# Performance work log

Hardware: AMD Instinct MI355X
Metric: run time of the kernel (lower is better)

## Reference

```python
"""Two layers of a hybrid diffusion / flow-matching backbone over latent grid tokens with an un-noised context prefix.

Inputs:
  x      (BATCH, SEQ, D_MODEL)      noisy latent tokens, flattened grid (row = t // GRID_W, col = t % GRID_W)
  c      (BATCH, D_MODEL)           per-sample conditioning vector (timestep + pooled condition)
  ctx    (BATCH, CTX_LEN, D_MODEL)  context tokens (no grid, no position)
  c_ctx  (D_MODEL,)                 learned constant modulation vector for context tokens
  per-layer parameters stacked on a leading DEPTH axis.
Output:
  latent stream (BATCH, SEQ, D_MODEL).

Each layer: [RMSNorm -> adaLN shift/scale -> single combined input projection -> parallel head groups
(A: Hyena order-2 bidirectional long convolution | B: 2-D neighbourhood attention + all context keys |
C: bidirectional RG-LRU continuing from the context scan state) -> concat -> output projection ->
RMSNorm -> adaLN gate -> residual], then [RMSNorm -> adaLN -> SwiGLU -> RMSNorm -> gate -> residual].
Context tokens use the same weights, are modulated by c_ctx and read only context tokens.
"""
import math
import jax
import jax.numpy as jnp
from jax import lax
import numpy as np

D_MODEL = 1024
BATCH = 2
SEQ = 16384
DEPTH = 2

GRID_W = 64
CTX_LEN = 256

HY_WIDTH = D_MODEL // 4
NA_HEAD_DIM = 64
NA_WIDTH = D_MODEL // 2
NA_HEADS = NA_WIDTH // NA_HEAD_DIM
LRU_WIDTH = D_MODEL // 4
LRU_BLOCKS = 4
MIX_WIDTH = HY_WIDTH + NA_WIDTH + LRU_WIDTH
IN_WIDTH = 3 * HY_WIDTH + 3 * NA_WIDTH + 2 * LRU_WIDTH

HY_ORDER = 2
HY_SHORT_CONV = 3
HY_BANDS = 16
HY_EMB = 2 * HY_BANDS + 1
HY_FILTER_HIDDEN = 64
HY_FAST_DECAY = 0.3
HY_SLOW_DECAY = 1.5
HY_DECAY_TARGET = 1e-2

NA_WIN_ROWS = 8
NA_WIN_COLS = 16
NA_COL_BLOCK = 16
NA_KEY_COLS = 32

LRU_CONV = 4
LRU_C = 8.0

D_FF = -(-8 * D_MODEL // (3 * 256)) * 256
RMS_EPS = 1e-6
NEG_INF = -1e30


def rmsnorm(x, g):
    xf = x.astype(jnp.float32)
    y = xf * lax.rsqrt(jnp.mean(xf * xf, axis=-1, keepdims=True) + RMS_EPS)
    return (y * g.astype(jnp.float32)).astype(x.dtype)


def modulation(cond, w, b):
    m = jax.nn.silu(cond) @ w + b
    return jnp.split(m, 6, axis=-1)


def conv_centred(x, w, b):
    K = w.shape[0]
    L = x.shape[1]
    pl = K // 2
    pr = K - 1 - pl
    xp = jnp.pad(x, ((0, 0), (pl, pr), (0, 0)))
    y = b
    for k in range(K):
        y = y + w[k] * xp[:, k:k + L]
    return y


def hyena_filters(L, f_w1, f_b1, f_w2, f_b2, f_w3, f_freq):
    t = jnp.arange(L, dtype=jnp.float32) / L
    bands = jnp.arange(1, HY_BANDS + 1, dtype=jnp.float32)
    ang = 2.0 * math.pi * t[:, None] * bands[None, :]
    z = jnp.concatenate([t[:, None], jnp.cos(ang), jnp.sin(ang)], axis=-1)
    h = jnp.sin(f_freq[0] * (z @ f_w1 + f_b1))
    h = jnp.sin(f_freq[1] * (h @ f_w2 + f_b2))
    k = (h @ f_w3).astype(jnp.float32).reshape(L, HY_ORDER, 2, HY_WIDTH)
    deltas = jnp.abs(jnp.linspace(math.log(HY_DECAY_TARGET) / HY_FAST_DECAY,
                                  math.log(HY_DECAY_TARGET) / HY_SLOW_DECAY,
                                  HY_WIDTH, dtype=jnp.float32))
    k = k * jnp.exp(-t[:, None, None, None] * deltas)
    kf = k[:, :, 0]
    kb = k[:, :, 1]
    k_circ = jnp.concatenate([kf, jnp.zeros_like(kf[:1]), kb[:0:-1]], axis=0)
    k_circ = k_circ / jnp.sum(jnp.abs(k_circ), axis=0, keepdims=True)
    return jnp.fft.rfft(k_circ, axis=0)


def fft_conv(u, k_f):
    L = u.shape[1]
    U = jnp.fft.rfft(u, n=2 * L, axis=1)
    return jnp.fft.irfft(U * k_f[None], n=2 * L, axis=1)[:, :L]


def hyena_mixer(p, conv_w, conv_b, filt, hy_bias):
    L = p.shape[1]
    u = conv_centred(p, conv_w, conv_b).astype(jnp.float32)
    v, x1, x2 = jnp.split(u, 3, axis=-1)
    k_f = hyena_filters(L, *filt)
    z = v
    for n, gate in enumerate((x1, x2)):
        z = gate * (fft_conv(z, k_f[:, n]) + hy_bias[n].astype(jnp.float32) * z)
    return z


def na_static(grid_w):
    n_cb = grid_w // NA_COL_BLOCK
    qc = np.arange(grid_w).reshape(n_cb, NA_COL_BLOCK)
    kc0 = np.clip(np.arange(n_cb) * NA_COL_BLOCK - NA_WIN_COLS // 2, 0, grid_w - NA_KEY_COLS)
    kc = kc0[:, None] + np.arange(NA_KEY_COLS)[None, :]
    start = np.clip(qc - NA_WIN_COLS // 2, 0, grid_w - NA_WIN_COLS)
    valid = (kc[:, None, :] >= start[:, :, None]) & (kc[:, None, :] < start[:, :, None] + NA_WIN_COLS)
    dc = np.clip(kc[:, None, :] - qc[:, :, None], -(NA_WIN_COLS - 1), NA_WIN_COLS - 1) + NA_WIN_COLS - 1
    return kc, valid, dc


def na_latent(q, k, v, k_ctx, v_ctx, rpb, rows):
    B, L, H, dh = q.shape
    kr = min(NA_WIN_ROWS, rows)
    kc, valid, dc = na_static(GRID_W)
    n_cb = kc.shape[0]
    n_loc = kr * NA_KEY_COLS
    scale = dh ** -0.5
    valid = jnp.asarray(valid)[:, :, None, :]
    qg = q.reshape(B, rows, n_cb, NA_COL_BLOCK, H, dh).transpose(1, 0, 4, 2, 3, 5)
    kg = k.reshape(B, rows, GRID_W, H, dh).transpose(0, 3, 1, 2, 4)
    vg = v.reshape(B, rows, GRID_W, H, dh).transpose(0, 3, 1, 2, 4)
    kcx = k_ctx.transpose(0, 2, 1, 3)
    vcx = v_ctx.transpose(0, 2, 1, 3)

    def row_step(args):
        q_r, r = args
        rs = jnp.clip(r - kr // 2, 0, rows - kr)
        k_blk = lax.dynamic_slice_in_dim(kg, rs, kr, axis=2)[:, :, :, kc]
        v_blk = lax.dynamic_slice_in_dim(vg, rs, kr, axis=2)[:, :, :, kc]
        s_loc = jnp.einsum('bhnqd,bhrnkd->bhnqrk', q_r, k_blk).astype(jnp.float32) * scale
        dr = rs + jnp.arange(kr) - r + NA_WIN_ROWS - 1
        bias = rpb[:, dr][:, :, dc].transpose(0, 2, 3, 1, 4)
        s_loc = jnp.where(valid, s_loc + bias[None].astype(jnp.float32), NEG_INF)
        s_ctx = jnp.einsum('bhnqd,bhcd->bhnqc', q_r, kcx).astype(jnp.float32) * scale
        s = jnp.concatenate([s_loc.reshape(B, H, n_cb, NA_COL_BLOCK, n_loc), s_ctx], axis=-1)
        p = jax.nn.softmax(s, axis=-1)
        p_loc = p[..., :n_loc].reshape(B, H, n_cb, NA_COL_BLOCK, kr, NA_KEY_COLS).astype(v.dtype)
        p_ctx = p[..., n_loc:].astype(v.dtype)
        return (jnp.einsum('bhnqrk,bhrnkd->bhnqd', p_loc, v_blk)
                + jnp.einsum('bhnqc,bhcd->bhnqd', p_ctx, vcx))

    o = lax.map(row_step, (qg, jnp.arange(rows)))
    return o.transpose(1, 0, 3, 4, 2, 5).reshape(B, L, H * dh)


def attn_ctx(q, k, v):
    B, Lc, H, dh = q.shape
    s = jnp.einsum('bqhd,bkhd->bhqk', q, k).astype(jnp.float32) * (dh ** -0.5)
    p = jax.nn.softmax(s, axis=-1).astype(v.dtype)
    return jnp.einsum('bhqk,bkhd->bqhd', p, v).reshape(B, Lc, H * dh)


def linear_scan(a, b, h0, reverse):
    idx = -1 if reverse else 0
    b = b.at[:, idx].add(a[:, idx] * h0)

    def combine(e1, e2):
        a1, b1 = e1
        a2, b2 = e2
        return a1 * a2, a2 * b1 + b2

    _, h = lax.associative_scan(combine, (a, b), reverse=reverse, axis=1)
    return h


def rglru_coeffs(u, wa, ba, wi, bi, lam):
    B, L, C = u.shape
    ub = u.reshape(B, L, LRU_BLOCKS, C // LRU_BLOCKS)
    r = jax.nn.sigmoid(jnp.einsum('blnc,ncd->blnd', ub, wa.astype(jnp.float32)).reshape(B, L, C) + ba)
    i = jax.nn.sigmoid(jnp.einsum('blnc,ncd->blnd', ub, wi.astype(jnp.float32)).reshape(B, L, C) + bi)
    log_a = -LRU_C * r * jax.nn.softplus(-lam.astype(jnp.float32))
    a = jnp.exp(log_a)
    b = jnp.sqrt(-jnp.expm1(2.0 * log_a)) * (i * u)
    return a, b


def lru_mixer(p, pc, conv_w, conv_b, wa, ba, wi, bi, lam, with_ctx_out):
    xr, xg = jnp.split(p, 2, axis=-1)
    xr_c, xg_c = jnp.split(pc, 2, axis=-1)
    u = conv_centred(xr, conv_w, conv_b).astype(jnp.float32)
    u_c = conv_centred(xr_c, conv_w, conv_b).astype(jnp.float32)
    h_lat = 0.0
    h_ctx = 0.0
    for d, rev in enumerate((False, True)):
        a_c, b_c = rglru_coeffs(u_c, wa[d], ba[d], wi[d], bi[d], lam[d])
        hc = linear_scan(a_c, b_c, jnp.zeros_like(b_c[:, 0]), rev)
        h_end = hc[:, 0] if rev else hc[:, -1]
        a_l, b_l = rglru_coeffs(u, wa[d], ba[d], wi[d], bi[d], lam[d])
        h_lat = h_lat + linear_scan(a_l, b_l, h_end, rev)
        h_ctx = h_ctx + hc
    y = (h_lat * jax.nn.gelu(xg.astype(jnp.float32))).astype(p.dtype)
    if not with_ctx_out:
        return y, None
    yc = (h_ctx * jax.nn.gelu(xg_c.astype(jnp.float32))).astype(p.dtype)
    return y, yc


def mixer(h, hc, rows, with_ctx_out, w_in, w_out, hy_conv_w, hy_conv_b, hy_filt, hy_bias, na_rpb, lru_params):
    B, L, _ = h.shape
    Lc = hc.shape[1]
    s1 = 3 * HY_WIDTH
    s2 = s1 + 3 * NA_WIDTH
    p = h @ w_in
    pc = hc @ w_in
    y_hy = hyena_mixer(p[..., :s1], hy_conv_w, hy_conv_b, hy_filt, hy_bias).astype(h.dtype)
    qkv = p[..., s1:s2].reshape(B, L, 3, NA_HEADS, NA_HEAD_DIM)
    qkv_c = pc[..., s1:s2].reshape(B, Lc, 3, NA_HEADS, NA_HEAD_DIM)
    y_na = na_latent(qkv[:, :, 0], qkv[:, :, 1], qkv[:, :, 2], qkv_c[:, :, 1], qkv_c[:, :, 2], na_rpb, rows)
    y_lru, yc_lru = lru_mixer(p[..., s2:], pc[..., s2:], *lru_params, with_ctx_out)
    y = jnp.concatenate([y_hy, y_na, y_lru], axis=-1) @ w_out
    if not with_ctx_out:
        return y, None
    yc_hy = hyena_mixer(pc[..., :s1], hy_conv_w, hy_conv_b, hy_filt, hy_bias).astype(hc.dtype)
    yc_na = attn_ctx(qkv_c[:, :, 0], qkv_c[:, :, 1], qkv_c[:, :, 2])
    yc = jnp.concatenate([yc_hy, yc_na, yc_lru], axis=-1) @ w_out
    return y, yc


def swiglu(h, w_gu, w_down):
    g, u = jnp.split(h @ w_gu, 2, axis=-1)
    return (jax.nn.silu(g) * u) @ w_down


def setup_inputs(seed: int = 0) -> dict:
    key = jax.random.key(seed)
    ks = jax.random.split(key, 32)
    f32 = jnp.float32
    D = D_MODEL
    blk = LRU_WIDTH // LRU_BLOCKS

    def nrm(i, shape, scale):
        return scale * jax.random.normal(ks[i], shape, f32)

    a8 = jax.random.uniform(ks[28], (DEPTH, 2, LRU_WIDTH), f32, 0.9, 0.999)
    a_base = a8 ** (1.0 / LRU_C)
    lru_lam = jnp.log(a_base) - jnp.log1p(-a_base)
    return {
        'x': nrm(0, (BATCH, SEQ, D), 1.0),
        'c': nrm(1, (BATCH, D), 1.0),
        'ctx': nrm(2, (BATCH, CTX_LEN, D), 1.0),
        'c_ctx': nrm(3, (D,), 1.0),
        'ada_w': nrm(4, (DEPTH, D, 6 * D), D ** -0.5),
        'ada_b': nrm(5, (DEPTH, 6 * D), 0.02),
        'g_mix_pre': 1.0 + nrm(6, (DEPTH, D), 0.02),
        'g_mix_post': 1.0 + nrm(7, (DEPTH, D), 0.02),
        'g_ffn_pre': 1.0 + nrm(8, (DEPTH, D), 0.02),
        'g_ffn_post': 1.0 + nrm(9, (DEPTH, D), 0.02),
        'w_in': nrm(10, (DEPTH, D, IN_WIDTH), D ** -0.5),
        'w_out': nrm(11, (DEPTH, MIX_WIDTH, D), MIX_WIDTH ** -0.5),
        'hy_conv_w': nrm(12, (DEPTH, HY_SHORT_CONV, 3 * HY_WIDTH), HY_SHORT_CONV ** -0.5),
        'hy_conv_b': nrm(13, (DEPTH, 3 * HY_WIDTH), 0.02),
        'hy_f_w1': nrm(14, (DEPTH, HY_EMB, HY_FILTER_HIDDEN), HY_EMB ** -0.5),
        'hy_f_b1': nrm(15, (DEPTH, HY_FILTER_HIDDEN), 0.02),
        'hy_f_w2': nrm(16, (DEPTH, HY_FILTER_HIDDEN, HY_FILTER_HIDDEN), HY_FILTER_HIDDEN ** -0.5),
        'hy_f_b2': nrm(17, (DEPTH, HY_FILTER_HIDDEN), 0.02),
        'hy_f_w3': nrm(18, (DEPTH, HY_FILTER_HIDDEN, HY_ORDER * 2 * HY_WIDTH), HY_FILTER_HIDDEN ** -0.5),
        'hy_f_freq': 1.0 + nrm(19, (DEPTH, 2, HY_FILTER_HIDDEN), 0.1),
        'hy_bias': nrm(20, (DEPTH, HY_ORDER, HY_WIDTH), 1.0),
        'na_rpb': nrm(21, (DEPTH, NA_HEADS, 2 * NA_WIN_ROWS - 1, 2 * NA_WIN_COLS - 1), 0.02),
        'lru_conv_w': nrm(22, (DEPTH, LRU_CONV, LRU_WIDTH), LRU_CONV ** -0.5),
        'lru_conv_b': nrm(23, (DEPTH, LRU_WIDTH), 0.02),
        'lru_wa': nrm(24, (DEPTH, 2, LRU_BLOCKS, blk, blk), blk ** -0.5),
        'lru_ba': nrm(25, (DEPTH, 2, LRU_WIDTH), 0.02),
        'lru_wi': nrm(26, (DEPTH, 2, LRU_BLOCKS, blk, blk), blk ** -0.5),
        'lru_bi': nrm(27, (DEPTH, 2, LRU_WIDTH), 0.02),
        'lru_lam': lru_lam,
        'ffn_w_gu': nrm(29, (DEPTH, D, 2 * D_FF), D ** -0.5),
        'ffn_w_down': nrm(30, (DEPTH, D_FF, D), D_FF ** -0.5),
    }


def reference(x, c, ctx, c_ctx, ada_w, ada_b, g_mix_pre, g_mix_post, g_ffn_pre, g_ffn_post,
              w_in, w_out, hy_conv_w, hy_conv_b, hy_f_w1, hy_f_b1, hy_f_w2, hy_f_b2, hy_f_w3,
              hy_f_freq, hy_bias, na_rpb, lru_conv_w, lru_conv_b, lru_wa, lru_ba, lru_wi, lru_bi,
              lru_lam, ffn_w_gu, ffn_w_down):
    rows = x.shape[1] // GRID_W
    xc = ctx
    for l in range(DEPTH):
        with_ctx_out = l < DEPTH - 1
        sh_m, sc_m, gt_m, sh_f, sc_f, gt_f = [t[:, None, :] for t in modulation(c, ada_w[l], ada_b[l])]
        csh_m, csc_m, cgt_m, csh_f, csc_f, cgt_f = modulation(c_ctx, ada_w[l], ada_b[l])

        h = rmsnorm(x, g_mix_pre[l]) * (1.0 + sc_m) + sh_m
        hc = rmsnorm(xc, g_mix_pre[l]) * (1.0 + csc_m) + csh_m
        hy_filt = (hy_f_w1[l], hy_f_b1[l], hy_f_w2[l], hy_f_b2[l], hy_f_w3[l], hy_f_freq[l])
        lru_params = (lru_conv_w[l], lru_conv_b[l], lru_wa[l], lru_ba[l], lru_wi[l], lru_bi[l], lru_lam[l])
        y, yc = mixer(h, hc, rows, with_ctx_out, w_in[l], w_out[l], hy_conv_w[l], hy_conv_b[l],
                      hy_filt, hy_bias[l], na_rpb[l], lru_params)
        x = x + gt_m * rmsnorm(y, g_mix_post[l])

        h = rmsnorm(x, g_ffn_pre[l]) * (1.0 + sc_f) + sh_f
        x = x + gt_f * rmsnorm(swiglu(h, ffn_w_gu[l], ffn_w_down[l]), g_ffn_post[l])

        if with_ctx_out:
            xc = xc + cgt_m * rmsnorm(yc, g_mix_post[l])
            hc = rmsnorm(xc, g_ffn_pre[l]) * (1.0 + csc_f) + csh_f
            xc = xc + cgt_f * rmsnorm(swiglu(hc, ffn_w_gu[l], ffn_w_down[l]), g_ffn_post[l])
    return x
```

## Files before the change

### kernel.hip

```cpp
#include <hip/hip_runtime.h>
#include <cstdio>
#include <cstdint>
#include <cmath>

#define LAS __attribute__((address_space(3)))
typedef unsigned short bf16_t;
typedef short bf16x8 __attribute__((ext_vector_type(8)));
typedef float f32x4 __attribute__((ext_vector_type(4)));
typedef float f32x2 __attribute__((ext_vector_type(2)));
typedef unsigned u32x4 __attribute__((ext_vector_type(4)));
typedef unsigned u32x2 __attribute__((ext_vector_type(2)));

constexpr int D = 1024, NB = 2, SEQ = 16384, DEPTH = 2, GRIDW = 64, GROWS = 256, CTXL = 256;
constexpr int NLAT = NB * SEQ, NCTX = NB * CTXL, MT = NLAT + NCTX;
constexpr int HYW = 256, NAW = 512, NHEAD = 8, DH = 64, LRW = 256, INW = 2816, DFF = 2816;
constexpr int NPTV = 1280;
constexpr int NQKL = 1536;
constexpr int FPOS = SEQ + CTXL;

constexpr size_t MiB = 1u << 20;
constexpr size_t WS_CTL = 0;
constexpr size_t WS_WIN = 1 * MiB, WS_WOUT = 12 * MiB, WS_WGU = 16 * MiB, WS_WDN = 38 * MiB;
constexpr size_t WS_MOD = 49 * MiB;
constexpr size_t WS_XC = 50 * MiB;
constexpr size_t WS_H2 = 52 * MiB;
constexpr size_t WS_KN = 61 * MiB;
constexpr size_t WS_H = 64 * MiB;
constexpr size_t WS_Y = 129 * MiB;
constexpr size_t WS_PTV = 194 * MiB;
constexpr size_t WS_QKL = WS_PTV + (size_t)NPTV * MT * 2;
constexpr size_t WS_ACT = WS_PTV;
constexpr size_t WS_YMIX = 373 * MiB;
constexpr size_t WS_KF = 438 * MiB;
constexpr size_t WS_KFC = 502 * MiB;
constexpr size_t WS_AGG = 504 * MiB;
constexpr size_t WS_LW = 62 * MiB;
constexpr size_t WS_YHT = 470 * MiB;
constexpr size_t WS_END = 508 * MiB;
constexpr size_t WS_HF = WS_H, WS_HR = WS_H + (size_t)MT * LRW * 4;
constexpr size_t WS_Z1 = WS_Y;
static_assert(WS_QKL + (size_t)MT * NQKL * 2 <= WS_YMIX && WS_ACT + (size_t)MT * DFF * 2 <= WS_YMIX, "ws map");
static_assert(WS_HR + (size_t)MT * LRW * 4 <= WS_Y && WS_Z1 + (size_t)256 * 2 * SEQ * 4 <= WS_PTV, "ws map");

__device__ __forceinline__ int opaque_i(int v) { asm volatile("" : "+v"(v)); return v; }
__device__ __forceinline__ unsigned f2bf(float f) { unsigned u = __float_as_uint(f); return (u + 0x7fffu + ((u >> 16) & 1u)) >> 16; }
__device__ __forceinline__ unsigned pk2(float lo, float hi) { return f2bf(lo) | (f2bf(hi) << 16); }
__device__ __forceinline__ float bf2f(unsigned h) { return __uint_as_float(h << 16); }
__device__ __forceinline__ float wave_sum(float v) {
#pragma unroll
    for (int o = 1; o < 64; o <<= 1) v += __shfl_xor(v, o);
    return v;
}
__device__ __forceinline__ float wave_max(float v) {
#pragma unroll
    for (int o = 1; o < 64; o <<= 1) v = fmaxf(v, __shfl_xor(v, o));
    return v;
}
__device__ __forceinline__ float silu_f(float g) { return g * __builtin_amdgcn_rcpf(1.0f + __builtin_amdgcn_exp2f(-1.44269504089f * g)); }
__device__ __forceinline__ float sigmoid_f(float g) { return 1.0f / (1.0f + expf(-g)); }
__device__ __forceinline__ float gelu_tanh(float x) { const float u = 0.7978845608028654f * (x + 0.044715f * x * x * x); return 0.5f * x * (1.0f + tanhf(u)); }

namespace pg8 {
constexpr int BM = 256, BK = 64, HALF = 128, HTB = HALF * BK * 2, STAGE_BYTES = 8 * HTB;
#ifndef MK_WGM
#define MK_WGM 8
#endif
constexpr int WGM = MK_WGM;
__host__ __device__ __forceinline__ int lds_byte(int r, int c) { const int st = (r >> 4) * 2 + (c >> 5), rr = r & 15, cc = c & 31, ob = rr * 64 + cc * 2; return st * 1024 + (ob ^ (((ob >> 9) & 1) << 5)); }
__host__ __device__ __forceinline__ void stage_rc(int b, int& R, int& C) { const int st = b / 1024, sb = b % 1024, swz = sb ^ (((sb >> 9) & 1) << 5); R = (st >> 1) * 16 + swz / 64; C = (st & 1) * 32 + (swz % 64) / 2; }
__host__ __device__ __forceinline__ int perm32(int rho) { const int n = rho >> 4, i = rho & 15; return 8 * (i >> 2) + 4 * n + (i & 3); }

struct GSeg { const bf16_t* A; const bf16_t* B; bf16_t* C; int nM, nN, ldc, epi; };
struct GPhase { GSeg s0, s1; int n0, total, K, pad; };
struct Unit { const char* a; const char* b; bf16_t* C; int ldc, epi, pm, pn; };

struct Sched {
    GPhase ph; int G, c;
    __device__ __forceinline__ bool next(int i, Unit& u) const {
        const long L = (long)i * G + c; if (L >= ph.total) return false;
        int wgid = (int)L; { const int nwg = ph.total, q = nwg / 8, r = nwg % 8, xcd = wgid % 8, off = wgid / 8; wgid = (xcd < r ? xcd * (q + 1) : r * (q + 1) + (xcd - r) * q) + off; }
        const bool first = wgid < ph.n0; if (!first) wgid -= ph.n0;
        const bf16_t* A = first ? ph.s0.A : ph.s1.A; const bf16_t* B = first ? ph.s0.B : ph.s1.B; bf16_t* C = first ? ph.s0.C : ph.s1.C;
        const int nM = first ? ph.s0.nM : ph.s1.nM, nN = first ? ph.s0.nN : ph.s1.nN;
        u.ldc = first ? ph.s0.ldc : ph.s1.ldc; u.epi = first ? ph.s0.epi : ph.s1.epi; u.C = C;
        const int nig = WGM * nN, gid = wgid / nig, fm = gid * WGM, gsz = (nM - fm) < WGM ? (nM - fm) : WGM;
        u.pm = fm + ((wgid % nig) % gsz); u.pn = (wgid % nig) / gsz;
        u.a = (const char*)A + (size_t)u.pm * BM * ph.K * 2; u.b = (const char*)B + (size_t)u.pn * BM * ph.K * 2;
        return true;
    }
};

__device__ __forceinline__ unsigned cvt_pk_bf16(float lo, float hi) { unsigned r; asm volatile("v_cvt_pk_bf16_f32 %0, %1, %2" : "=v"(r) : "v"(lo), "v"(hi)); return r; }

struct Epi {
    __device__ __forceinline__ void operator()(const f32x4 (&acc)[2][2][4][2], const Unit& u, int wr, int wc, int fr, int fq) const {
        const int row0 = u.pm * BM + wr * 64 + fr;
        if (u.epi == 0) {
            const int col0 = u.pn * BM + wc * 32 + 8 * fq;
#pragma unroll
            for (int ai = 0; ai < 2; ++ai)
#pragma unroll
                for (int m = 0; m < 4; ++m) { bf16_t* rowp = u.C + (size_t)(row0 + ai * HALF + m * 16) * u.ldc + col0;
#pragma unroll
                    for (int bj = 0; bj < 2; ++bj) { const f32x4 v0 = acc[ai][bj][m][0], v1 = acc[ai][bj][m][1];
                        u32x4 w; w.x = cvt_pk_bf16(v0[0], v0[1]); w.y = cvt_pk_bf16(v0[2], v0[3]); w.z = cvt_pk_bf16(v1[0], v1[1]); w.w = cvt_pk_bf16(v1[2], v1[3]);
                        *(u32x4*)(rowp + bj * HALF) = w; } }
        } else {
            const int col0 = u.pn * HALF + wc * 32 + 8 * fq;
#pragma unroll
            for (int ai = 0; ai < 2; ++ai)
#pragma unroll
                for (int m = 0; m < 4; ++m) { bf16_t* rowp = u.C + (size_t)(row0 + ai * HALF + m * 16) * u.ldc + col0;
                    const f32x4 g0 = acc[ai][0][m][0], g1 = acc[ai][0][m][1], u0 = acc[ai][1][m][0], u1 = acc[ai][1][m][1];
                    u32x4 w; w.x = cvt_pk_bf16(silu_f(g0[0]) * u0[0], silu_f(g0[1]) * u0[1]); w.y = cvt_pk_bf16(silu_f(g0[2]) * u0[2], silu_f(g0[3]) * u0[3]);
                    w.z = cvt_pk_bf16(silu_f(g1[0]) * u1[0], silu_f(g1[1]) * u1[1]); w.w = cvt_pk_bf16(silu_f(g1[2]) * u1[2], silu_f(g1[3]) * u1[3]);
                    *(u32x4*)rowp = w; }
        }
    }
};

__device__ __forceinline__ void gemm_phase(LAS unsigned char* lds, const Sched& S, const Epi& E) {
    const int tid = opaque_i(threadIdx.x), wid = __builtin_amdgcn_readfirstlane(tid >> 6), lane = tid & 63, wr = wid >> 2, wc = wid & 3, fr = lane & 15, fq = lane >> 4;
    const int K = S.ph.K, nt = K / BK;
    unsigned voffA[2], voffB[2];
#pragma unroll
    for (int i = 0; i < 2; ++i) { int R, C; stage_rc(tid * 16 + i * 8192, R, C); const int Rb = (R & ~31) + perm32(R & 31);
        voffA[i] = (unsigned)(R * K + C) * 2u; voffB[i] = (unsigned)(Rb * K + C) * 2u; }
    const size_t kstep = (size_t)(BK * 2);
    const size_t hstep = (size_t)HALF * K * 2;
    const unsigned ldsw = (unsigned)wid * 1024u;
    const int aoff = lds_byte(wr * 64 + fr, fq * 8), boff = lds_byte(wc * 32 + fr, fq * 8);
#define PG8_SA(b, h) (((b) * 2 + (h)) * HTB)
#define PG8_SB(b, h) ((4 + (b) * 2 + (h)) * HTB)
#define PG8_STAGE(bufoff, gbase, voff) do { _Pragma("unroll") for (int _i = 0; _i < 2; ++_i) \
        __builtin_amdgcn_global_load_lds((const unsigned*)((const char*)(gbase) + (voff)[_i]), (LAS unsigned*)(lds + (bufoff) + ldsw + _i * 8192), 16, 0, 0); } while (0)
#define PG8_LDA(dst, b, h) do { _Pragma("unroll") for (int m = 0; m < 4; ++m) _Pragma("unroll") for (int k = 0; k < 2; ++k) dst[m][k] = *(const LAS bf16x8*)(lds + PG8_SA(b, h) + aoff + m * 2048 + k * 1024); } while (0)
#define PG8_LDB(dst, b, h) do { _Pragma("unroll") for (int n = 0; n < 2; ++n) _Pragma("unroll") for (int k = 0; k < 2; ++k) dst[n][k] = *(const LAS bf16x8*)(lds + PG8_SB(b, h) + boff + n * 2048 + k * 1024); } while (0)
#define PG8_MMA(ai, bj, At, Bt) do { __builtin_amdgcn_s_setprio(1); _Pragma("unroll") for (int m = 0; m < 4; ++m) _Pragma("unroll") for (int n = 0; n < 2; ++n) _Pragma("unroll") for (int k = 0; k < 2; ++k) \
        acc[ai][bj][m][n] = __builtin_amdgcn_mfma_f32_16x16x32_bf16(Bt[n][k], At[m][k], acc[ai][bj][m][n], 0, 0, 0); __builtin_amdgcn_s_setprio(0); } while (0)
#define PG8_WAIT_V(n) asm volatile("s_waitcnt vmcnt(" #n ")" ::: "memory")
#define PG8_WAIT_L(n) asm volatile("s_waitcnt lgkmcnt(" #n ")" ::: "memory")
#define PG8_BAR __builtin_amdgcn_s_barrier()
#define PG8_SCHED __builtin_amdgcn_sched_barrier(0)
    Unit cur, nxt; int ui = 0;
    if (!S.next(0, cur)) return;
    f32x4 acc[2][2][4][2];
#pragma unroll
    for (int a = 0; a < 2; ++a)
#pragma unroll
        for (int b = 0; b < 2; ++b)
#pragma unroll
            for (int m = 0; m < 4; ++m)
#pragma unroll
                for (int n = 0; n < 2; ++n) acc[a][b][m][n] = (f32x4){0.f, 0.f, 0.f, 0.f};
    bf16x8 At[4][2], B0[2][2], B1[2][2];
    const char* cA = cur.a; const char* cB = cur.b;
    PG8_STAGE(PG8_SB(0, 0), cB, voffB); PG8_STAGE(PG8_SB(0, 1), cB + hstep, voffB); PG8_STAGE(PG8_SA(0, 0), cA, voffA); PG8_STAGE(PG8_SA(0, 1), cA + hstep, voffA);
    if (wr == 1) PG8_BAR;
    PG8_WAIT_V(2); PG8_BAR;
    PG8_STAGE(PG8_SB(1, 0), cB + kstep, voffB); PG8_STAGE(PG8_SA(1, 0), cA + kstep, voffA); PG8_STAGE(PG8_SB(1, 1), cB + hstep + kstep, voffB);
    PG8_WAIT_V(6); PG8_BAR;
    for (;;) {
        const bool has_next = S.next(ui + 1, nxt);
        const char* nA = has_next ? nxt.a : cA; const char* nB = has_next ? nxt.b : cB;
        for (int t = 0; t < nt; t += 2) {
            const bool last = (t == nt - 2);
            const char* a1 = cA + (size_t)(t + 1) * kstep;
            const char* a2 = last ? nA : cA + (size_t)(t + 2) * kstep; const char* b2 = last ? nB : cB + (size_t)(t + 2) * kstep;
            const char* a3 = a2 + kstep; const char* b3 = b2 + kstep;
            PG8_LDB(B0, 0, 0); PG8_LDB(B1, 0, 1); PG8_SCHED; PG8_LDA(At, 0, 0); PG8_STAGE(PG8_SA(1, 1), a1 + hstep, voffA);
            PG8_WAIT_V(8); PG8_WAIT_L(0); PG8_BAR; PG8_MMA(0, 0, At, B0); PG8_MMA(0, 1, At, B1); PG8_BAR; PG8_SCHED;
            PG8_LDA(At, 0, 1); PG8_STAGE(PG8_SB(0, 0), b2, voffB); PG8_STAGE(PG8_SB(0, 1), b2 + hstep, voffB); PG8_STAGE(PG8_SA(0, 0), a2, voffA);
            PG8_WAIT_V(8); PG8_WAIT_L(0); PG8_BAR; PG8_MMA(1, 0, At, B0); PG8_MMA(1, 1, At, B1); PG8_BAR; PG8_SCHED;
            PG8_LDB(B0, 1, 0); PG8_LDB(B1, 1, 1); PG8_SCHED; PG8_LDA(At, 1, 0); PG8_STAGE(PG8_SA(0, 1), a2 + hstep, voffA);
            PG8_WAIT_V(8); PG8_WAIT_L(0); PG8_BAR; PG8_MMA(0, 0, At, B0); PG8_MMA(0, 1, At, B1); PG8_BAR; PG8_SCHED;
            PG8_LDA(At, 1, 1); PG8_STAGE(PG8_SB(1, 0), b3, voffB); PG8_STAGE(PG8_SB(1, 1), b3 + hstep, voffB); PG8_STAGE(PG8_SA(1, 0), a3, voffA);
            PG8_WAIT_V(8); PG8_WAIT_L(0); PG8_BAR; PG8_MMA(1, 0, At, B0); PG8_MMA(1, 1, At, B1); PG8_BAR; PG8_SCHED;
        }
        if (wr == 0) PG8_BAR;
        E(acc, cur, wr, wc, fr, fq);
        if (!has_next) break;
#pragma unroll
        for (int a = 0; a < 2; ++a)
#pragma unroll
            for (int b = 0; b < 2; ++b)
#pragma unroll
                for (int m = 0; m < 4; ++m)
#pragma unroll
                    for (int n = 0; n < 2; ++n) acc[a][b][m][n] = (f32x4){0.f, 0.f, 0.f, 0.f};
        cur = nxt; cA = nA; cB = nB; ++ui;
        if (wr == 1) PG8_BAR;
    }
    PG8_WAIT_V(0);
    PG8_BAR;
#undef PG8_SA
#undef PG8_SB
#undef PG8_STAGE
#undef PG8_LDA
#undef PG8_LDB
#undef PG8_MMA
#undef PG8_WAIT_V
#undef PG8_WAIT_L
#undef PG8_BAR
#undef PG8_SCHED
}
}
__device__ __forceinline__ int wrowmap(int kind, int n0) {
    if (kind == 0) { if (n0 < 768) return n0; if (n0 < 1792) return 1280 + (n0 - 768); if (n0 < 2304) return 768 + (n0 - 1792); return n0; }
    if (kind == 2) { if (n0 < DFF) return 256 * (n0 / 128) + (n0 % 128); const int m = n0 - DFF; return 256 * (m / 128) + 128 + (m % 128); }
    return n0;
}
__device__ __forceinline__ void transpose_item(const float* W, int K, int N, bf16_t* WT, int kind, LAS float* scr, int item, int lane) {
    const int nblk = N / 32, kb = item / nblk, nb = item % nblk, k0 = 64 * kb, n0 = 32 * nb, r0 = wrowmap(kind, n0);
    float wv[32];
#pragma unroll
    for (int i = 0; i < 32; ++i) { const int kk = 2 * i + (lane >> 5); wv[i] = W[(size_t)(k0 + kk) * N + n0 + (lane & 31)]; }
#pragma unroll
    for (int i = 0; i < 32; ++i) { const int kk = 2 * i + (lane >> 5); scr[kk * 33 + (lane & 31)] = wv[i]; }
    asm volatile("s_waitcnt lgkmcnt(0)" ::: "memory");
    const int c = lane & 7;
#pragma unroll
    for (int j = 0; j < 4; ++j) { const int n = (lane >> 3) + 8 * j; const LAS float* s = scr + (8 * c) * 33 + n;
        u32x4 o; o.x = pk2(s[0 * 33], s[1 * 33]); o.y = pk2(s[2 * 33], s[3 * 33]); o.z = pk2(s[4 * 33], s[5 * 33]); o.w = pk2(s[6 * 33], s[7 * 33]);
        *(u32x4*)(WT + (size_t)(r0 + n) * K + k0 + 8 * c) = o; }
    asm volatile("s_waitcnt lgkmcnt(0)" ::: "memory");
}
constexpr int WI_IN = (D / 64) * (INW / 32), WI_OUT = (D / 64) * (D / 32), WI_GU = (D / 64) * (2 * DFF / 32), WI_DN = (DFF / 64) * (D / 32), WI_LAYER = WI_IN + WI_OUT + WI_GU + WI_DN;
__device__ __forceinline__ void wconv_item(int it, const float* w_in, const float* w_out, const float* w_gu, const float* w_dn, unsigned char* ws, LAS float* scr, int lane) {
    const int l = it / WI_LAYER; int r = it % WI_LAYER;
    if (r < WI_IN) { transpose_item(w_in + (size_t)l * D * INW, D, INW, (bf16_t*)(ws + WS_WIN) + (size_t)l * INW * D, 0, scr, r, lane); return; } r -= WI_IN;
    if (r < WI_OUT) { transpose_item(w_out + (size_t)l * D * D, D, D, (bf16_t*)(ws + WS_WOUT) + (size_t)l * D * D, 1, scr, r, lane); return; } r -= WI_OUT;
    if (r < WI_GU) { transpose_item(w_gu + (size_t)l * D * 2 * DFF, D, 2 * DFF, (bf16_t*)(ws + WS_WGU) + (size_t)l * 2 * DFF * D, 2, scr, r, lane); return; } r -= WI_GU;
    transpose_item(w_dn + (size_t)l * DFF * D, DFF, D, (bf16_t*)(ws + WS_WDN) + (size_t)l * D * DFF, 1, scr, r, lane);
}
static __device__ constexpr float C32T[16] = {1.000000000e+00f, 9.807852804e-01f, 9.238795325e-01f, 8.314696123e-01f, 7.071067812e-01f, 5.555702330e-01f, 3.826834324e-01f, 1.950903220e-01f, 0.0f, -1.950903220e-01f, -3.826834324e-01f, -5.555702330e-01f, -7.071067812e-01f, -8.314696123e-01f, -9.238795325e-01f, -9.807852804e-01f};
static __device__ constexpr float S32T[16] = {0.000000000e+00f, 1.950903220e-01f, 3.826834324e-01f, 5.555702330e-01f, 7.071067812e-01f, 8.314696123e-01f, 9.238795325e-01f, 9.807852804e-01f, 1.000000000e+00f, 9.807852804e-01f, 9.238795325e-01f, 8.314696123e-01f, 7.071067812e-01f, 5.555702330e-01f, 3.826834324e-01f, 1.950903220e-01f};
static __device__ constexpr float C64T[32] = {1.000000000e+00f, 9.951847267e-01f, 9.807852804e-01f, 9.569403357e-01f, 9.238795325e-01f, 8.819212643e-01f, 8.314696123e-01f, 7.730104534e-01f, 7.071067812e-01f, 6.343932842e-01f, 5.555702330e-01f, 4.713967368e-01f, 3.826834324e-01f, 2.902846773e-01f, 1.950903220e-01f, 9.801714033e-02f, 0.0f, -9.801714033e-02f, -1.950903220e-01f, -2.902846773e-01f, -3.826834324e-01f, -4.713967368e-01f, -5.555702330e-01f, -6.343932842e-01f, -7.071067812e-01f, -7.730104534e-01f, -8.314696123e-01f, -8.819212643e-01f, -9.238795325e-01f, -9.569403357e-01f, -9.807852804e-01f, -9.951847267e-01f};
static __device__ constexpr float S64T[32] = {0.000000000e+00f, 9.801714033e-02f, 1.950903220e-01f, 2.902846773e-01f, 3.826834324e-01f, 4.713967368e-01f, 5.555702330e-01f, 6.343932842e-01f, 7.071067812e-01f, 7.730104534e-01f, 8.314696123e-01f, 8.819212643e-01f, 9.238795325e-01f, 9.569403357e-01f, 9.807852804e-01f, 9.951847267e-01f, 1.000000000e+00f, 9.951847267e-01f, 9.807852804e-01f, 9.569403357e-01f, 9.238795325e-01f, 8.819212643e-01f, 8.314696123e-01f, 7.730104534e-01f, 7.071067812e-01f, 6.343932842e-01f, 5.555702330e-01f, 4.713967368e-01f, 3.826834324e-01f, 2.902846773e-01f, 1.950903220e-01f, 9.801714033e-02f};

namespace fft {
constexpr int L = SEQ, N2 = 2 * SEQ;
constexpr int XSLOTS = 17904;
constexpr int LDS_X_BYTES = XSLOTS * 8;
constexpr int LDS_RED = LDS_X_BYTES;
typedef LAS f32x2* xptr;
typedef unsigned spec_t;
__device__ __forceinline__ unsigned pack_h2(float lo, float hi) { typedef _Float16 h2v __attribute__((ext_vector_type(2))); const h2v v = {(_Float16)lo, (_Float16)hi}; return __builtin_bit_cast(unsigned, v); }
__device__ __forceinline__ f32x2 unpack_h2(unsigned w) { typedef _Float16 h2v __attribute__((ext_vector_type(2))); const h2v v = __builtin_bit_cast(h2v, w); return (f32x2){(float)v.x, (float)v.y}; }
__device__ __forceinline__ f32x2 cmul(f32x2 a, f32x2 b) { return (f32x2){a.x * b.x - a.y * b.y, a.x * b.y + a.y * b.x}; }
__device__ __forceinline__ f32x2 cmulc(f32x2 a, f32x2 b) { return (f32x2){a.x * b.x + a.y * b.y, a.y * b.x - a.x * b.y}; }
__device__ __forceinline__ f32x2 expi(float x) { float s, c; sincospif(x, &s, &c); return (f32x2){c, s}; }
constexpr __host__ __device__ int bitrev(int j, int R) { int r = 0; for (int b = 1; b < R; b <<= 1) { r = (r << 1) | (j & 1); j >>= 1; } return r; }

template <int R, int S, bool INV> struct Stage {
    static __device__ __forceinline__ void run(f32x2 (&a)[R]) {
#pragma unroll
        for (int base = 0; base < R; base += 2 * S)
#pragma unroll
            for (int k = 0; k < S; ++k) {
                const int i0 = base + k, i1 = i0 + S, ti = k * (16 / S);
                const f32x2 u = a[i0], v = a[i1]; a[i0] = u + v; const f32x2 d = u - v;
                if (ti == 0) a[i1] = d;
                else if (ti == 8) a[i1] = INV ? (f32x2){-d.y, d.x} : (f32x2){d.y, -d.x};
                else { const float c = C32T[ti], s = S32T[ti]; a[i1] = INV ? (f32x2){d.x * c - d.y * s, d.x * s + d.y * c} : (f32x2){d.x * c + d.y * s, d.y * c - d.x * s}; }
            }
        if constexpr (S > 1) Stage<R, S / 2, INV>::run(a);
    }
};
template <int R, bool INV> __device__ __forceinline__ void dft(f32x2 (&a)[R]) {
    Stage<R, R / 2, INV>::run(a);
    f32x2 t[R];
#pragma unroll
    for (int j = 0; j < R; ++j) t[j] = a[bitrev(j, R)];
#pragma unroll
    for (int j = 0; j < R; ++j) a[j] = t[j];
}
template <int R, bool CONJ> __device__ __forceinline__ void twiddle(f32x2 (&a)[R], f32x2 w) {
    f32x2 tw[R]; tw[0] = (f32x2){1.f, 0.f}; tw[1] = w;
#pragma unroll
    for (int j = 2; j < R; ++j) tw[j] = cmul(tw[j >> 1], tw[j - (j >> 1)]);
#pragma unroll
    for (int j = 1; j < R; ++j) a[j] = CONJ ? cmulc(a[j], tw[j]) : cmul(a[j], tw[j]);
}
__device__ __forceinline__ void bar() { __syncthreads(); }
__device__ __forceinline__ int opaque(int v) { return opaque_i(v); }

__device__ __forceinline__ void fwd12(xptr X, int tid) {
    f32x2 a[32];
    { const int p0 = tid + (tid >> 4);
#pragma unroll
      for (int q = 0; q < 32; ++q) a[q] = X[p0 + 560 * q];
      dft<32, false>(a); twiddle<32, false>(a, expi(-(float)opaque(tid) * (1.0f / 8192.0f)));
#pragma unroll
      for (int q = 0; q < 32; ++q) X[p0 + 560 * q] = a[q]; }
    bar();
    { const int blk = tid >> 4, np = tid & 15, p0 = 560 * blk + np;
#pragma unroll
      for (int q = 0; q < 32; ++q) a[q] = X[p0 + 17 * q];
      dft<32, false>(a); twiddle<32, false>(a, expi(-(float)opaque(np) * (1.0f / 256.0f)));
#pragma unroll
      for (int q = 0; q < 32; ++q) X[p0 + 17 * q] = a[q]; }
    bar();
}
__device__ __forceinline__ void inv21(xptr X, int tid, f32x2 (&a)[32]) {
    { const int blk = tid >> 4, np = tid & 15, p0 = 560 * blk + np;
#pragma unroll
      for (int q = 0; q < 32; ++q) a[q] = X[p0 + 17 * q];
      twiddle<32, true>(a, expi(-(float)opaque(np) * (1.0f / 256.0f))); dft<32, true>(a);
#pragma unroll
      for (int q = 0; q < 32; ++q) X[p0 + 17 * q] = a[q]; }
    bar();
    { const int p0 = tid + (tid >> 4);
#pragma unroll
      for (int q = 0; q < 32; ++q) a[q] = X[p0 + 560 * q];
      twiddle<32, true>(a, expi(-(float)opaque(tid) * (1.0f / 8192.0f))); dft<32, true>(a); }
}
template <int MODE> __device__ __forceinline__ void pass3(xptr X, int tid, spec_t* G, float scale) {
    u32x2 kv[2][8];
    if (MODE == 1) {
#pragma unroll
        for (int gi = 0; gi < 2; ++gi)
#pragma unroll
            for (int j2 = 0; j2 < 8; ++j2) kv[gi][j2] = *(const u32x2*)(G + j2 * 2048 + 2 * (tid + 512 * gi));
    }
#pragma unroll
    for (int gi = 0; gi < 2; ++gi) {
        const int g = tid + 512 * gi, p0 = 17 * g + 16 * (g >> 5);
        f32x2 a[16];
#pragma unroll
        for (int q = 0; q < 16; ++q) a[q] = X[p0 + q];
        dft<16, false>(a);
        if (MODE == 0) {
#pragma unroll
            for (int j = 0; j < 16; j += 2) { u32x2 o; o.x = pack_h2(a[j].x * scale, a[j].y * scale); o.y = pack_h2(a[j + 1].x * scale, a[j + 1].y * scale); *(u32x2*)(G + (j >> 1) * 2048 + 2 * g) = o; }
        } else {
#pragma unroll
            for (int j = 0; j < 16; j += 2) { const u32x2 k2 = kv[gi][j >> 1]; a[j] = cmul(a[j], unpack_h2(k2.x)); a[j + 1] = cmul(a[j + 1], unpack_h2(k2.y)); }
            dft<16, true>(a);
#pragma unroll
            for (int q = 0; q < 16; ++q) X[p0 + q] = a[q];
        }
        asm volatile("" ::: "memory");
    }
    if (MODE == 1) bar();
}
__device__ __forceinline__ f32x2 wN(f32x2 base, int q) { return cmul(base, (f32x2){C64T[q], -S64T[q]}); }

__device__ __forceinline__ void filter_unit(LAS unsigned char* lds, const bf16_t* kf, const bf16_t* kb, spec_t* KFo) {
    xptr X = (xptr)lds; LAS float* red = (LAS float*)(lds + LDS_RED);
    const int tid = opaque_i(threadIdx.x), p0 = tid + (tid >> 4);
    const f32x2 base = expi(-(float)tid * (1.0f / 16384.0f));
    float nrm = 0.f;
    {   float fv[32], bv[32];
#pragma unroll
        for (int q = 0; q < 32; ++q) { const int n = tid + 512 * q; fv[q] = bf2f(kf[n]); bv[q] = bf2f(kb[n >= 1 ? L - n : 0]); }
#pragma unroll
        for (int q = 0; q < 32; ++q) { const int n = tid + 512 * q; const float f = fv[q], b = n >= 1 ? bv[q] : 0.f; nrm += fabsf(f) + fabsf(b); X[p0 + 560 * q] = (f32x2){f + b, 0.f}; } }
    nrm = wave_sum(nrm); if ((tid & 63) == 0) red[tid >> 6] = nrm;
    bar();
    float tot = 0.f;
#pragma unroll
    for (int i = 0; i < 8; ++i) tot += red[i];
    const float scale = 1.0f / tot;
    fwd12(X, tid); pass3<0>(X, tid, KFo, scale);
    bar();
    asm volatile("" ::: "memory");
    {   float fv[32], bv[32];
        const int tq = opaque(tid);
#pragma unroll
        for (int q = 0; q < 32; ++q) { const int n = tq + 512 * q; fv[q] = bf2f(kf[n]); bv[q] = bf2f(kb[n >= 1 ? L - n : 0]); }
#pragma unroll
        for (int q = 0; q < 32; ++q) { const int n = tq + 512 * q; const float d = fv[q] - (n >= 1 ? bv[q] : 0.f); const f32x2 w = wN(base, q); X[p0 + 560 * q] = (f32x2){d * w.x, d * w.y}; } }
    bar();
    fwd12(X, tid); pass3<0>(X, tid, KFo + L, scale);
    bar();
}

__device__ __forceinline__ void stage_row(LAS unsigned char* lds, const bf16_t* row, int tid_) {
    const int tid = opaque(tid_), wv = __builtin_amdgcn_readfirstlane(tid >> 6), lane = tid & 63;
#pragma unroll
    for (int it = 0; it < 8; ++it) { const int e = (it * 8 + wv) * 64 + lane, b = e >> 11, ck = e & 2047;
        __builtin_amdgcn_global_load_lds((const unsigned*)(row + (size_t)b * SEQ + 8 * ck), (LAS unsigned*)(lds + (it * 8 + wv) * 1024), 16, 0, 0); }
}
__device__ __forceinline__ f32x2 conv3_lds(const LAS bf16_t* S, int n, float w0, float w1, float w2, float wb) {
    const int nm = n > 0 ? n - 1 : 0, np = n + 1 < SEQ ? n + 1 : SEQ - 1; const float wm = n > 0 ? w0 : 0.f, wp = n + 1 < SEQ ? w2 : 0.f;
    const float a0 = wb + w1 * bf2f(S[n]) + wm * bf2f(S[nm]) + wp * bf2f(S[np]);
    const float a1 = wb + w1 * bf2f(S[SEQ + n]) + wm * bf2f(S[SEQ + nm]) + wp * bf2f(S[SEQ + np]);
    return (f32x2){a0, a1};
}
__device__ __forceinline__ void hyena_unit(LAS unsigned char* lds, int c, const bf16_t* PTV, const spec_t* KFc, size_t ostride, const float* cw, const float* cb, const float* hbias,
                                           unsigned* Zs, unsigned* Rs, bf16_t* YMIX, int pm = 0) {
    xptr X = (xptr)lds;
    const int tid = opaque_i(threadIdx.x), p0 = tid + (tid >> 4);
#ifdef MK_HY_EXTRA
    for (int xr_ = 0; xr_ < MK_HY_EXTRA; ++xr_) {
        f32x2 dmy[32];
        bar(); fwd12(X, tid); pass3<1>(X, tid, KFc, 1.f); inv21(X, tid, dmy);
#pragma unroll
        for (int q = 0; q < 32; ++q) asm volatile("" :: "v"(dmy[q].x), "v"(dmy[q].y));
        bar();
    }
#endif
    f32x2 a[32];
    { const float w0 = cw[c], w1 = cw[768 + c], w2 = cw[1536 + c], wb = cb[c];
      bar(); stage_row(lds, PTV + (size_t)c * MT, tid); bar();
      const int t0 = opaque(tid);
#pragma unroll
      for (int q0 = 0; q0 < 32; q0 += 8) {
#pragma unroll
          for (int q = q0; q < q0 + 8; ++q) a[q] = conv3_lds((const LAS bf16_t*)lds, t0 + 512 * q, w0, w1, w2, wb);
          asm volatile("" ::: "memory"); }
      bar(); }
#pragma unroll 1
    for (int order = 0; order < 2; ++order) {
        const spec_t* Ke = KFc + (size_t)order * ostride; const spec_t* Ko = Ke + L;
        { const int t1 = opaque(tid);
#pragma unroll
          for (int q = 0; q < 32; ++q) { const unsigned zp = pg8::cvt_pk_bf16(a[q].x, a[q].y); Zs[t1 + 512 * q] = zp; X[p0 + 560 * q] = (f32x2){bf2f(zp & 0xffffu), bf2f(zp >> 16)}; } }
        bar();
#ifdef MK_HY_PM
        if (!(pm & 2))
#endif
        { fwd12(X, tid); pass3<1>(X, tid, const_cast<spec_t*>(Ke), 1.f); inv21(X, tid, a); }
        { const int t2 = opaque(tid);
#pragma unroll
          for (int q = 0; q < 32; ++q) Rs[t2 + 512 * q] = pg8::cvt_pk_bf16(a[q].x, a[q].y); }
        asm volatile("" ::: "memory");
        const int t3 = opaque(tid); const f32x2 base1 = expi(-(float)t3 * (1.0f / 16384.0f));
#pragma unroll
        for (int q = 0; q < 32; ++q) { const unsigned zp = Zs[t3 + 512 * q]; a[q] = (f32x2){bf2f(zp & 0xffffu), bf2f(zp >> 16)}; }
#pragma unroll
        for (int q = 0; q < 32; ++q) X[p0 + 560 * q] = cmul(a[q], wN(base1, q));
        bar();
#ifdef MK_HY_PM
        if (!(pm & 2))
#endif
        { fwd12(X, tid); pass3<1>(X, tid, const_cast<spec_t*>(Ko), 1.f); inv21(X, tid, a); }
        const int grow = (order == 0 ? 256 : 512) + c;
        const float g0 = cw[grow], g1 = cw[768 + grow], g2 = cw[1536 + grow], gb = cb[grow], hb = hbias[order * 256 + c];
        { const int t4 = opaque(tid); const f32x2 base2 = expi(-(float)t4 * (1.0f / 16384.0f));
#pragma unroll
          for (int q0 = 0; q0 < 32; q0 += 16) { unsigned r1p[16];
#pragma unroll
              for (int q = 0; q < 16; ++q) r1p[q] = Rs[t4 + 512 * (q0 + q)];
#pragma unroll
              for (int q = 0; q < 16; ++q) a[q0 + q] = (f32x2){bf2f(r1p[q] & 0xffffu), bf2f(r1p[q] >> 16)} + cmulc(a[q0 + q], wN(base2, q0 + q));
              asm volatile("" ::: "memory"); } }
        bar();
        stage_row(lds, PTV + (size_t)grow * MT, tid);
        bar();
        { const int t5 = opaque(tid);
#pragma unroll
          for (int q0 = 0; q0 < 32; q0 += 16) { unsigned zqp[16];
#pragma unroll
              for (int q = 0; q < 16; ++q) zqp[q] = Zs[t5 + 512 * (q0 + q)];
#pragma unroll
              for (int q = 0; q < 16; ++q) { const f32x2 gt = conv3_lds((const LAS bf16_t*)lds, t5 + 512 * (q0 + q), g0, g1, g2, gb);
                  a[q0 + q] = (f32x2){gt.x * (a[q0 + q].x * (1.0f / (float)N2) + hb * bf2f(zqp[q] & 0xffffu)), gt.y * (a[q0 + q].y * (1.0f / (float)N2) + hb * bf2f(zqp[q] >> 16))}; }
              asm volatile("" ::: "memory"); } }
        bar();
    }
    { bf16_t* yp = YMIX + (size_t)c * MT + tid;
#pragma unroll
      for (int q = 0; q < 32; ++q) { const unsigned pw_ = pg8::cvt_pk_bf16(a[q].x, a[q].y); yp[0] = (bf16_t)(pw_ & 0xffffu); yp[SEQ] = (bf16_t)(pw_ >> 16); yp += 512; asm volatile("" : "+v"(yp)); } }
}
}

constexpr int MK_LDS_BYTES = 147456;
static_assert(fft::LDS_RED + 64 <= MK_LDS_BYTES, "LDS map");
namespace lru {
constexpr int TC = 64, NCH = 260, NSU = 130;
constexpr int RS = 264, RSB = RS * 2;
constexpr int XR_OFF = 0, XR_BYTES = (TC + 3) * RSB;
constexpr int XG_OFF = XR_OFF + XR_BYTES;
constexpr int HY_OFF = XG_OFF + TC * RSB;
constexpr int CW_OFF = HY_OFF + TC * RSB;
constexpr int CAR_OFF = CW_OFF + 5 * 1024;
constexpr int U_OFF = CAR_OFF + 4 * 1024;
constexpr int LDS_END = U_OFF + TC * RSB;
static_assert(LDS_END <= 147456 - 64 && (U_OFF % 16) == 0 && (XG_OFF % 16) == 0 && (HY_OFF % 16) == 0 && (CW_OFF % 16) == 0, "lru LDS map");
constexpr float LOG2E = 1.4426950408889634f;
struct Params {
    const bf16_t* QKL; const bf16_t* LW;
    const float *cw, *cb, *ba, *bi, *lam;
    f32x2* AGG;
    bf16_t* YMIX;
};
__device__ __forceinline__ int chunk_row0(int b, int k) { return k < 4 ? NLAT + b * CTXL + 64 * k : b * SEQ + 64 * (k - 4); }
__device__ __forceinline__ float fsig(float x) { return __builtin_amdgcn_rcpf(1.0f + __builtin_amdgcn_exp2f(-LOG2E * x)); }

struct LaneConst { int ch[2]; };
struct DirConst { bf16x8 Bf[2][2][2]; float ba[2], bi[2], sp2[2]; };
__device__ __forceinline__ void load_dir(const Params& P, int dir, int n, int hf, int l15, int kg, const LaneConst& lc, DirConst& dc) {
#pragma unroll
    for (int ty = 0; ty < 2; ++ty)
#pragma unroll
        for (int cc = 0; cc < 2; ++cc)
#pragma unroll
            for (int ks = 0; ks < 2; ++ks) dc.Bf[ty][cc][ks] = *(const bf16x8*)(P.LW + ((((size_t)dir * 4 + n) * 2 + ty) * 64 + 32 * hf + 16 * cc + l15) * 64 + 32 * ks + 8 * kg);
#pragma unroll
    for (int cc = 0; cc < 2; ++cc) { dc.ba[cc] = P.ba[dir * 256 + lc.ch[cc]]; dc.bi[cc] = P.bi[dir * 256 + lc.ch[cc]]; dc.sp2[cc] = -8.0f * LOG2E * log1pf(expf(-P.lam[dir * 256 + lc.ch[cc]])); }
}
template <bool FINAL, int DIR>
__device__ __forceinline__ void tile_dir(LAS unsigned char* lds, const LaneConst& lc, const DirConst& dc, int n, int lane, int ss, LAS bf16_t* Hs, float (&car)[2], float (&Pm)[2], float (&Qm)[2]) {
    const int l15 = lane & 15, kg = lane >> 4;
    const LAS bf16_t* UU = (const LAS bf16_t*)(lds + U_OFF);
    bf16x8 Af[2];
#pragma unroll
    for (int ks = 0; ks < 2; ++ks) Af[ks] = *(const LAS bf16x8*)(UU + (16 * ss + l15) * RS + 64 * n + 32 * ks + 8 * kg);
#pragma unroll
    for (int cc = 0; cc < 2; ++cc) {
        f32x4 ar = (f32x4){0.f, 0.f, 0.f, 0.f}, ai = ar;
        ar = __builtin_amdgcn_mfma_f32_16x16x32_bf16(Af[0], dc.Bf[0][cc][0], ar, 0, 0, 0); ar = __builtin_amdgcn_mfma_f32_16x16x32_bf16(Af[1], dc.Bf[0][cc][1], ar, 0, 0, 0);
        ai = __builtin_amdgcn_mfma_f32_16x16x32_bf16(Af[0], dc.Bf[1][cc][0], ai, 0, 0, 0); ai = __builtin_amdgcn_mfma_f32_16x16x32_bf16(Af[1], dc.Bf[1][cc][1], ai, 0, 0, 0);
        const int ch = lc.ch[cc];
        float av[4], bv[4];
#pragma unroll
        for (int rg = 0; rg < 4; ++rg) { const int r = 16 * ss + 4 * kg + rg;
            const float u = bf2f(UU[r * RS + ch]);
            const float rgt = fsig(ar[rg] + dc.ba[cc]), igt = fsig(ai[rg] + dc.bi[cc]);
            const float x2 = rgt * dc.sp2[cc]; const float a = __builtin_amdgcn_exp2f(x2), a2 = a * a;
            av[rg] = a; bv[rg] = __builtin_amdgcn_sqrtf(fmaxf(1.0f - a2, 0.f)) * (igt * u); }
        float Pl = 1.f, Ql = 0.f;
#pragma unroll
        for (int i = 0; i < 4; ++i) { const int rg = DIR == 0 ? i : 3 - i; Ql = av[rg] * Ql + bv[rg]; Pl *= av[rg]; }
        const int pos = DIR == 0 ? kg : 3 - kg;
        { const int src = DIR == 0 ? lane - 16 : lane + 16; const float Pp = __shfl(Pl, src), Qp = __shfl(Ql, src); if (pos >= 1) { Ql = Pl * Qp + Ql; Pl = Pl * Pp; } }
        { const int src = DIR == 0 ? lane - 32 : lane + 32; const float Pp = __shfl(Pl, src), Qp = __shfl(Ql, src); if (pos >= 2) { Ql = Pl * Qp + Ql; Pl = Pl * Pp; } }
        const int lastsrc = DIR == 0 ? l15 + 48 : l15;
        const float Pt = __shfl(Pl, lastsrc), Qt = __shfl(Ql, lastsrc);
        if (FINAL) {
            const int src = DIR == 0 ? lane - 16 : lane + 16; float Pe = __shfl(Pl, src), Qe = __shfl(Ql, src); if (pos == 0) { Pe = 1.f; Qe = 0.f; }
            float h = Pe * car[cc] + Qe;
#pragma unroll
            for (int i = 0; i < 4; ++i) { const int rg = DIR == 0 ? i : 3 - i; h = av[rg] * h + bv[rg]; Hs[(16 * ss + 4 * kg + rg) * RS + ch] = (bf16_t)pg8::cvt_pk_bf16(h, h); }
            car[cc] = Pt * car[cc] + Qt;
        } else { Qm[cc] = Pt * Qm[cc] + Qt; Pm[cc] = Pt * Pm[cc]; }
    }
}
__device__ __forceinline__ void load_chunk(LAS unsigned char* lds, const Params& P, int b, int k, bool with_xg, int tid) {
    const int Ls = k < 4 ? CTXL : SEQ, kk = k < 4 ? k : k - 4, seq0 = k < 4 ? NLAT + b * CTXL : b * SEQ, t0 = 64 * kk - 2;
    {   u32x4 vr[5];
#pragma unroll
        for (int i5 = 0; i5 < 5; ++i5) { const int e = tid + 512 * i5, i = e >> 5, cchunk = e & 31, t = t0 + i;
            vr[i5] = (u32x4){0u, 0u, 0u, 0u};
            if (e < (TC + 3) * 32 && t >= 0 && t < Ls) vr[i5] = *(const u32x4*)(P.QKL + (size_t)(seq0 + t) * NQKL + 1024 + 8 * cchunk); }
#pragma unroll
        for (int i5 = 0; i5 < 5; ++i5) { const int e = tid + 512 * i5, i = e >> 5, cchunk = e & 31; if (e < (TC + 3) * 32) *(LAS u32x4*)(lds + XR_OFF + i * RSB + cchunk * 16) = vr[i5]; }
        asm volatile("" ::: "memory"); }
    if (with_xg) { u32x4 vg[4];
#pragma unroll
        for (int i4 = 0; i4 < 4; ++i4) { const int e = tid + 512 * i4, i = e >> 5, cchunk = e & 31; vg[i4] = *(const u32x4*)(P.QKL + (size_t)(seq0 + 64 * kk + i) * NQKL + 1280 + 8 * cchunk); }
#pragma unroll
        for (int i4 = 0; i4 < 4; ++i4) { const int e = tid + 512 * i4, i = e >> 5, cchunk = e & 31; *(LAS u32x4*)(lds + XG_OFF + i * RSB + cchunk * 16) = vg[i4]; }
    }
}
template <bool FINAL>
__device__ __forceinline__ void super_unit(LAS unsigned char* lds, const Params& P, int su) {
    const int tid = opaque_i(threadIdx.x), lane = tid & 63, wid = tid >> 6, n = wid >> 1, hf = wid & 1, l15 = lane & 15, kg = lane >> 4;
    const bool isctx = su >= 256; const int b = isctx ? (su - 256) >> 2 : su >> 7, s = isctx ? ((su - 256) & 3) >> 1 : 2 + (su & 127), k0 = isctx ? (su - 256) & 3 : 2 * s, nchk = isctx ? 1 : 2;
    LAS float* CW = (LAS float*)(lds + CW_OFF); LAS float* CAR = (LAS float*)(lds + CAR_OFF);
    f32x2* AGG64 = P.AGG; f32x2* AGG128 = P.AGG + (size_t)2 * NCH * 2 * 256;
    __syncthreads();
    for (int e = tid; e < 5 * 256; e += 512) CW[e] = e < 1024 ? P.cw[e] : P.cb[e - 1024];
    if (FINAL) {
        const int dir = tid >> 8, ch = tid & 255;
        const f32x2* a64 = AGG64 + ((size_t)b * NCH * 2 + dir) * 256 + ch;
        const f32x2* a128 = AGG128 + ((size_t)b * NSU * 2 + dir) * 256 + ch;
        const int nc = isctx ? (dir == 0 ? k0 : 3 - k0) : 4;
        const int npos = nc + (isctx ? 0 : (dir == 0 ? s - 2 : 129 - s));
        float h = 0.f;
#pragma unroll 1
        for (int p0 = 0; p0 < 132; p0 += 33) {
            if (p0 >= npos) break;
            f32x2 v[33];
#pragma unroll
            for (int i = 0; i < 33; ++i) { const int p = p0 + i, pc = p < npos ? p : 0;
                const f32x2* src = pc < nc ? a64 + (size_t)(dir == 0 ? pc : 3 - pc) * 512 : a128 + (size_t)(dir == 0 ? 2 + (pc - nc) : 129 - (pc - nc)) * 512;
                v[i] = *src; }
#pragma unroll
            for (int i = 0; i < 33; ++i) { const bool live = p0 + i < npos; h = (live ? v[i].x : 1.f) * h + (live ? v[i].y : 0.f); }
        }
        if (dir == 0) CAR[0 * 512 + ch] = h;
        else if (isctx) CAR[0 * 512 + 256 + ch] = h;
        else { CAR[1 * 512 + 256 + ch] = h; const f32x2 v = AGG64[(((size_t)b * NCH + k0 + 1) * 2 + 1) * 256 + ch]; CAR[0 * 512 + 256 + ch] = v.x * h + v.y; }
    }
    LaneConst lc;
#pragma unroll
    for (int cc = 0; cc < 2; ++cc) lc.ch[cc] = 64 * n + 32 * hf + 16 * cc + l15;
    float car0[2] = {0.f, 0.f};
    float P0m[2][2], Q0m[2][2];
#pragma unroll 1
    for (int j = 0; j < nchk; ++j) {
        const int k = k0 + j, row0 = chunk_row0(b, k);
        if (j > 0) __syncthreads();
#ifdef MK_LRU_XL
        if (!FINAL) for (int xl_ = 0; xl_ < MK_LRU_XL; ++xl_) { load_chunk(lds, P, b, k, FINAL, tid); __syncthreads(); }
#endif
        load_chunk(lds, P, b, k, FINAL, tid);
        __syncthreads();
        {
            const int cg8 = 8 * (tid & 31); const LAS float* CWr = (const LAS float*)(lds + CW_OFF); const LAS bf16_t* XRr = (const LAS bf16_t*)(lds + XR_OFF);
            f32x4 wl[5], wh[5];
#pragma unroll
            for (int kx = 0; kx < 5; ++kx) { wl[kx] = *(const LAS f32x4*)(CWr + kx * 256 + cg8); wh[kx] = *(const LAS f32x4*)(CWr + kx * 256 + cg8 + 4); }
#pragma unroll
            for (int i = 0; i < 4; ++i) { const int tok = (tid >> 5) + 16 * i; f32x4 lo = wl[4], hi = wh[4];
#pragma unroll
                for (int kx = 0; kx < 4; ++kx) { const u32x4 xw = *(const LAS u32x4*)(XRr + (tok + kx) * RS + cg8);
                    lo[0] += wl[kx][0] * bf2f(xw.x & 0xffffu); lo[1] += wl[kx][1] * bf2f(xw.x >> 16); lo[2] += wl[kx][2] * bf2f(xw.y & 0xffffu); lo[3] += wl[kx][3] * bf2f(xw.y >> 16);
                    hi[0] += wh[kx][0] * bf2f(xw.z & 0xffffu); hi[1] += wh[kx][1] * bf2f(xw.z >> 16); hi[2] += wh[kx][2] * bf2f(xw.w & 0xffffu); hi[3] += wh[kx][3] * bf2f(xw.w >> 16); }
                u32x4 pw; pw.x = pg8::cvt_pk_bf16(lo[0], lo[1]); pw.y = pg8::cvt_pk_bf16(lo[2], lo[3]); pw.z = pg8::cvt_pk_bf16(hi[0], hi[1]); pw.w = pg8::cvt_pk_bf16(hi[2], hi[3]);
                *(LAS u32x4*)(lds + U_OFF + tok * RSB + cg8 * 2) = pw; }
        }
        __syncthreads();
        {
            float carF[2], carR[2], PmF[2] = {1.f, 1.f}, QmF[2] = {0.f, 0.f}, PmR[2] = {1.f, 1.f}, QmR[2] = {0.f, 0.f};
            if (FINAL) {
#pragma unroll
                for (int cc = 0; cc < 2; ++cc) { carF[cc] = j == 1 ? car0[cc] : CAR[0 * 256 + lc.ch[cc]]; carR[cc] = CAR[j * 512 + 256 + lc.ch[cc]]; }
            } else { carF[0] = carF[1] = carR[0] = carR[1] = 0.f; }
            LAS bf16_t* H0 = (LAS bf16_t*)(lds + HY_OFF); LAS bf16_t* H1 = (LAS bf16_t*)(lds + XR_OFF);
            {   DirConst dc0, dc1; load_dir(P, 0, n, hf, l15, kg, lc, dc0); load_dir(P, 1, n, hf, l15, kg, lc, dc1);
#ifdef MK_LRU_XS
                if (!FINAL) for (int xs_ = 0; xs_ < MK_LRU_XS; ++xs_) { float c1_[2] = {0.f, 0.f}, c2_[2] = {0.f, 0.f}, p1_[2] = {1.f, 1.f}, q1_[2] = {0.f, 0.f}, p2_[2] = {1.f, 1.f}, q2_[2] = {0.f, 0.f};
#pragma unroll 1
                    for (int sx = 0; sx < 4; ++sx) { tile_dir<false, 0>(lds, lc, dc0, n, lane, sx, H0, c1_, p1_, q1_); tile_dir<false, 1>(lds, lc, dc1, n, lane, 3 - sx, H1, c2_, p2_, q2_); }
                    asm volatile("" :: "v"(p1_[0]), "v"(q1_[0]), "v"(p2_[1]), "v"(q2_[1])); }
#endif
#pragma unroll 1
                for (int sx = 0; sx < 4; ++sx) { tile_dir<FINAL, 0>(lds, lc, dc0, n, lane, sx, H0, carF, PmF, QmF); tile_dir<FINAL, 1>(lds, lc, dc1, n, lane, 3 - sx, H1, carR, PmR, QmR); } }
            if (FINAL) { car0[0] = carF[0]; car0[1] = carF[1]; }
            else {
#pragma unroll
                for (int cc = 0; cc < 2; ++cc) {
                    if (kg == 0) { AGG64[(((size_t)b * NCH + k) * 2 + 0) * 256 + lc.ch[cc]] = (f32x2){PmF[cc], QmF[cc]}; AGG64[(((size_t)b * NCH + k) * 2 + 1) * 256 + lc.ch[cc]] = (f32x2){PmR[cc], QmR[cc]}; }
                    if (j == 0) { P0m[0][cc] = PmF[cc]; Q0m[0][cc] = QmF[cc]; P0m[1][cc] = PmR[cc]; Q0m[1][cc] = QmR[cc]; }
                    else if (kg == 0) {
                        AGG128[(((size_t)b * NSU + s) * 2 + 0) * 256 + lc.ch[cc]] = (f32x2){P0m[0][cc] * PmF[cc], PmF[cc] * Q0m[0][cc] + QmF[cc]};
                        AGG128[(((size_t)b * NSU + s) * 2 + 1) * 256 + lc.ch[cc]] = (f32x2){P0m[1][cc] * PmR[cc], P0m[1][cc] * QmR[cc] + Q0m[1][cc]}; }
                }
            }
        }
        if (FINAL) {
            __syncthreads();
            for (int e = tid; e < TC * 32; e += 512) { const int i = e >> 5, cchunk = e & 31;
                const u32x4 hf4 = *(const LAS u32x4*)(lds + HY_OFF + i * RSB + cchunk * 16), hr4 = *(const LAS u32x4*)(lds + XR_OFF + i * RSB + cchunk * 16), xg4 = *(const LAS u32x4*)(lds + XG_OFF + i * RSB + cchunk * 16);
                u32x4 o;
#pragma unroll
                for (int w2 = 0; w2 < 4; ++w2) { float y2[2];
#pragma unroll
                    for (int hh = 0; hh < 2; ++hh) { const float hs = bf2f(hh ? hf4[w2] >> 16 : hf4[w2] & 0xffffu) + bf2f(hh ? hr4[w2] >> 16 : hr4[w2] & 0xffffu), xg = bf2f(hh ? xg4[w2] >> 16 : xg4[w2] & 0xffffu);
                        y2[hh] = hs * (xg * fsig(1.5957691216057308f * (xg + 0.044715f * xg * xg * xg))); }
                    o[w2] = pg8::cvt_pk_bf16(y2[0], y2[1]); }
                *(u32x4*)(P.YMIX + (size_t)(row0 + i) * D + 768 + 8 * cchunk) = o; }
        }
    }
}
}
namespace na {
constexpr float LOG2E = 1.4426950408889634f, QSCALE = 0.125f * LOG2E;
constexpr int KC_OFF = 0, VC_OFF = 32768;
constexpr int KL_OFF = 0, VL_OFF = 61440, RPB_OFF = 122880;
constexpr int LDS_END = RPB_OFF + 15 * 32 * 4;
static_assert(LDS_END <= 147456, "na LDS map");
struct Params { const bf16_t* QKL; const bf16_t* VT; const float* rpb; bf16_t* YMIX; };

struct RowState { f32x4 o[4]; float m, l; };
template <bool LOCAL>
__device__ __forceinline__ void chunk(LAS unsigned char* lds, RowState& st, const bf16x8 (&Qf)[2], int kbase, int kstride_pair, int vbase, int lane, int cq, int drbase, int kc0) {
    const int l15 = lane & 15, kg = lane >> 4;
    f32x4 S[8];
#pragma unroll
    for (int t = 0; t < 8; ++t) {
        const int krow = LOCAL ? (kbase + (t >> 1) * kstride_pair + (t & 1) * 16 * 128) : (kbase + t * 16 * 128);
        const int ka = krow + l15 * 128;
        const bf16x8 k0 = *(const LAS bf16x8*)(lds + ka + (((0 + kg) ^ (l15 & 7)) << 4));
        const bf16x8 k1 = *(const LAS bf16x8*)(lds + ka + (((4 + kg) ^ (l15 & 7)) << 4));
        f32x4 s = (f32x4){0.f, 0.f, 0.f, 0.f};
        s = __builtin_amdgcn_mfma_f32_16x16x32_bf16(k0, Qf[0], s, 0, 0, 0);
        s = __builtin_amdgcn_mfma_f32_16x16x32_bf16(k1, Qf[1], s, 0, 0, 0);
        S[t] = s;
    }
    int bidx[2][4];
    if (LOCAL) {
        const int start = min(max(cq - 8, 0), GRIDW - 16);
#pragma unroll
        for (int hh = 0; hh < 2; ++hh)
#pragma unroll
            for (int rg = 0; rg < 4; ++rg) { const int kcol = kc0 + 16 * hh + 4 * kg + rg; const bool valid = (kcol >= start) && (kcol < start + 16); bidx[hh][rg] = RPB_OFF + (drbase * 32 + (valid ? kcol - cq + 15 : 31)) * 4; }
    }
    float mx = -3.0e38f;
#pragma unroll
    for (int t = 0; t < 8; ++t) {
        if (LOCAL) {
#pragma unroll
            for (int rg = 0; rg < 4; ++rg) S[t][rg] = __builtin_fmaf(S[t][rg], QSCALE, *(const LAS float*)(lds + bidx[t & 1][rg] + (t >> 1) * 128));
        }
        mx = fmaxf(mx, fmaxf(fmaxf(S[t][0], S[t][1]), fmaxf(S[t][2], S[t][3])));
    }
    if (!LOCAL) mx *= QSCALE;
    mx = fmaxf(mx, __shfl_xor(mx, 16)); mx = fmaxf(mx, __shfl_xor(mx, 32));
    const float mn = fmaxf(st.m, mx), alpha = __builtin_amdgcn_exp2f(st.m - mn);
    st.m = mn; st.l *= alpha;
#pragma unroll
    for (int dt = 0; dt < 4; ++dt) st.o[dt] *= alpha;
    float ls = 0.f;
#pragma unroll
    for (int t = 0; t < 8; ++t)
#pragma unroll
        for (int rg = 0; rg < 4; ++rg) { const float p = __builtin_amdgcn_exp2f(LOCAL ? S[t][rg] - mn : __builtin_fmaf(S[t][rg], QSCALE, -mn)); S[t][rg] = p; ls += p; }
    st.l += ls;
#pragma unroll
    for (int j = 0; j < 4; ++j) {
        u32x4 pw; pw.x = pg8::cvt_pk_bf16(S[2 * j][0], S[2 * j][1]); pw.y = pg8::cvt_pk_bf16(S[2 * j][2], S[2 * j][3]); pw.z = pg8::cvt_pk_bf16(S[2 * j + 1][0], S[2 * j + 1][1]); pw.w = pg8::cvt_pk_bf16(S[2 * j + 1][2], S[2 * j + 1][3]);
        const bf16x8 Pf = __builtin_bit_cast(bf16x8, pw);
        const int vgb = vbase + j * 4096;
#pragma unroll
        for (int dt = 0; dt < 4; ++dt) { const int d = 16 * dt + l15, x = 2 * ((d >> 2) & 3);
            const u32x2 v0 = *(const LAS u32x2*)(lds + vgb + d * 64 + (((0 + kg) ^ x) << 3));
            const u32x2 v1 = *(const LAS u32x2*)(lds + vgb + d * 64 + (((4 + kg) ^ x) << 3));
            const u32x4 vw = (u32x4){v0.x, v0.y, v1.x, v1.y};
            st.o[dt] = __builtin_amdgcn_mfma_f32_16x16x32_bf16(__builtin_bit_cast(bf16x8, vw), Pf, st.o[dt], 0, 0, 0); }
    }
}
__device__ __forceinline__ void glds16(const void* g, LAS unsigned char* l) { __builtin_amdgcn_global_load_lds((const unsigned*)g, (LAS unsigned*)l, 16, 0, 0); }
__device__ __forceinline__ void stage_ctx(LAS unsigned char* lds, const Params& P, int b, int h) {
    const int tids = opaque_i(threadIdx.x), wv = __builtin_amdgcn_readfirstlane(tids >> 6), lane = tids & 63;
#pragma unroll
    for (int it = 0; it < 4; ++it) { const int e = (it * 8 + wv) * 64 + lane, key = e >> 3, c = (e & 7) ^ (key & 7);
        glds16(P.QKL + (size_t)(NLAT + b * CTXL + key) * NQKL + 512 + h * 64 + 8 * c, lds + KC_OFF + (it * 8 + wv) * 1024); }
#pragma unroll
    for (int it = 0; it < 4; ++it) { const int e = (it * 8 + wv) * 64 + lane, g32 = e >> 8, d = (e >> 2) & 63, j8l = (e & 3) ^ ((d >> 2) & 3);
        glds16(P.VT + (size_t)(h * 64 + d) * MT + NLAT + b * CTXL + 32 * g32 + 8 * j8l, lds + VC_OFF + (it * 8 + wv) * 1024); }
}
__device__ __forceinline__ void load_q(const Params& P, int row, int h, int lane, bf16x8 (&Qf)[2]) {
    const bf16_t* qp = P.QKL + (size_t)row * NQKL + h * 64 + 8 * (lane >> 4);
    Qf[0] = *(const bf16x8*)(qp); Qf[1] = *(const bf16x8*)(qp + 32);
}
__device__ __forceinline__ void finish_row(const Params& P, RowState& st, int row, int h, int lane) {
    float l = st.l; l += __shfl_xor(l, 16); l += __shfl_xor(l, 32);
    const float inv = 1.0f / l;
    bf16_t* op = P.YMIX + (size_t)row * D + 256 + h * 64 + 4 * (lane >> 4);
#pragma unroll
    for (int dt = 0; dt < 4; ++dt) { const f32x4 o = st.o[dt] * inv; u32x2 w; w.x = pg8::cvt_pk_bf16(o[0], o[1]); w.y = pg8::cvt_pk_bf16(o[2], o[3]); *(u32x2*)(op + 16 * dt) = w; }
}
__device__ __forceinline__ void init_row(RowState& st) {
#pragma unroll
    for (int dt = 0; dt < 4; ++dt) st.o[dt] = (f32x4){0.f, 0.f, 0.f, 0.f};
    st.m = -1.0e30f; st.l = 0.f;
}
__device__ __forceinline__ void latent_unit(LAS unsigned char* lds, const Params& P, int u, int pm = 0) {
    const int b = u >> 8, h = (u >> 5) & 7, n = (u >> 3) & 3, rr = u & 7, r0 = 32 * rr;
    const int tid = opaque_i(threadIdx.x), lane = tid & 63, w = tid >> 6, l15 = lane & 15;
    const int kc0 = n == 0 ? 0 : (n == 1 ? 8 : (n == 2 ? 24 : 32)), cq = 16 * n + l15;
    __syncthreads();
    stage_ctx(lds, P, b, h);
    __syncthreads();
    RowState st[4]; bf16x8 Qf[2][2];
    load_q(P, b * SEQ + (r0 + w) * GRIDW + cq, h, lane, Qf[0]);
#pragma unroll
    for (int g = 0; g < 4; ++g) { init_row(st[g]);
        load_q(P, b * SEQ + (r0 + 8 * ((g + 1) & 3) + w) * GRIDW + cq, h, lane, Qf[(g + 1) & 1]);
#pragma unroll 1
        for (int cc = 0; cc < 2; ++cc) {
#ifdef MK_NA_PM
            if (pm & 2) continue;
#endif
            chunk<false>(lds, st[g], Qf[g & 1], KC_OFF + cc * 128 * 128, 0, VC_OFF + cc * 4 * 4096, lane, 0, 0, 0); } }
    __syncthreads();
    for (int e = tid; e < 15 * 32; e += 512) { const int dr = e >> 5, dc = e & 31; *(LAS float*)(lds + RPB_OFF + e * 4) = dc < 31 ? P.rpb[(h * 15 + dr) * 31 + dc] * LOG2E : -1.0e30f; }
#pragma unroll
    for (int g = 0; g < 4; ++g) {
        const int rg0 = r0 + 8 * g, lo = max(rg0 - 4, 0), hi = min(rg0 + 10, GROWS - 1), nrows = hi - lo + 1;
        if (g > 0) __syncthreads();
        { const int wv = __builtin_amdgcn_readfirstlane(tid >> 6);
          for (int it = 0; it < nrows / 2; ++it) { const int e = (it * 8 + wv) * 64 + lane, key = e >> 3, kr = key >> 5, col = key & 31, c = (e & 7) ^ (key & 7);
              glds16(P.QKL + (size_t)(b * SEQ + (lo + kr) * GRIDW + kc0 + col) * NQKL + 512 + h * 64 + 8 * c, lds + KL_OFF + (it * 8 + wv) * 1024); }
          for (int it = 0; it < nrows / 2; ++it) { const int e = (it * 8 + wv) * 64 + lane, kr = e >> 8, d = (e >> 2) & 63, j8 = (e & 3) ^ ((d >> 2) & 3);
              glds16(P.VT + (size_t)(h * 64 + d) * MT + b * SEQ + (lo + kr) * GRIDW + kc0 + 8 * j8, lds + VL_OFF + (it * 8 + wv) * 1024); }
          if (nrows & 1) {
              const int it = nrows / 2;
              if (wv < 4) { const int e = (it * 8 + wv) * 64 + lane, key = e >> 3, kr = key >> 5, col = key & 31, c = (e & 7) ^ (key & 7);
                  glds16(P.QKL + (size_t)(b * SEQ + (lo + kr) * GRIDW + kc0 + col) * NQKL + 512 + h * 64 + 8 * c, lds + KL_OFF + (it * 8 + wv) * 1024);
                  const int e2 = e, kr2 = e2 >> 8, d = (e2 >> 2) & 63, j8 = (e2 & 3) ^ ((d >> 2) & 3);
                  glds16(P.VT + (size_t)(h * 64 + d) * MT + b * SEQ + (lo + kr2) * GRIDW + kc0 + 8 * j8, lds + VL_OFF + (it * 8 + wv) * 1024); } } }
        __syncthreads();
        const int r = rg0 + w, rs = min(max(r - 4, 0), GROWS - 8), row = b * SEQ + r * GRIDW + cq;
        if (g < 3) load_q(P, b * SEQ + (r0 + 8 * (g + 1) + w) * GRIDW + cq, h, lane, Qf[(g + 1) & 1]);
#pragma unroll 1
        for (int cc = 0; cc < 2; ++cc) { const int krel = rs - lo + 4 * cc;
#ifdef MK_NA_PM
            if (pm & 4) continue;
#endif
            chunk<true>(lds, st[g], Qf[g & 1], KL_OFF + krel * 32 * 128, 32 * 128, VL_OFF + krel * 4096, lane, cq, rs + 4 * cc - r + 7, kc0); }
        finish_row(P, st[g], row, h, lane);
    }
}
__device__ __forceinline__ void ctx_unit(LAS unsigned char* lds, const Params& P, int u) {
    const int b = u >> 4, h = (u >> 1) & 7, half = u & 1, tidc = opaque_i(threadIdx.x), lane = tidc & 63, w = tidc >> 6;
    __syncthreads();
    stage_ctx(lds, P, b, h);
    __syncthreads();
    RowState st; bf16x8 Qf[2]; init_row(st);
    const int row = NLAT + b * CTXL + 128 * half + 16 * w + (lane & 15);
    load_q(P, row, h, lane, Qf);
#pragma unroll 1
    for (int cc = 0; cc < 2; ++cc) chunk<false>(lds, st, Qf, KC_OFF + cc * 128 * 128, 0, VC_OFF + cc * 4 * 4096, lane, 0, 0, 0);
    finish_row(P, st, row, h, lane);
}
}

#include <hip/hip_cooperative_groups.h>
namespace cg = cooperative_groups;
constexpr int NPHASE = 2 + 9 * DEPTH;
constexpr int FEARLY = 496;

struct MKArgs { const float* in[31]; float* out; unsigned char* ws; int ph_lo, ph_hi; };

#define XB_TMO      128
#define XB_XCNT(j)  (256  + 64 * (j))
#define XB_XSUB(j)  (1280 + 64 * (j))
#define XB_XGEN(j)  (2304 + 64 * (j))
#define XB_TOP      3328
#define XB_TOPGEN   3392
#define XCD_BAR_WORDS 3456
#define XB_SPIN_CAP (1u << 22)

__device__ __forceinline__ unsigned xb_ld(unsigned* p)              { return __hip_atomic_load(p, __ATOMIC_RELAXED, __HIP_MEMORY_SCOPE_AGENT); }
__device__ __forceinline__ unsigned xb_add(unsigned* p, unsigned v) { return __hip_atomic_fetch_add(p, v, __ATOMIC_RELAXED, __HIP_MEMORY_SCOPE_AGENT); }
__device__ __forceinline__ unsigned xb_xcc_id() { return (unsigned)__builtin_amdgcn_s_getreg((3 << 11) | 20) & 0xFu; }
#define XB_SPIN(cond, bar) do { unsigned _sp = 0; while (cond) { __builtin_amdgcn_s_sleep(1); \
    if ((++_sp & 255u) == 0u) { if (xb_ld(&(bar)[XB_TMO])) break; if (_sp > XB_SPIN_CAP) { atomicAdd(&(bar)[XB_TMO], 1u); break; } } } } while (0)

struct XcdBarrier {
    unsigned* bar; unsigned x;
    volatile LAS unsigned* st;
};

__device__ __forceinline__ XcdBarrier xcd_barrier_post(unsigned* bar, volatile LAS unsigned* st) {
    XcdBarrier b; b.bar = bar; b.x = xb_xcc_id(); b.st = st;
    if (threadIdx.x == 0) (void)xb_add(&bar[XB_XCNT(b.x)], 1u);
    return b;
}
__device__ __forceinline__ void xcd_barrier_complete(unsigned* bar, unsigned x, unsigned& nloc, unsigned& nx) {
    const unsigned G = gridDim.x * gridDim.y * gridDim.z;
    unsigned sum, cnt, mine, sp = 0u;
    for (;;) {
        sum = 0u; cnt = 0u; mine = 0u;
#pragma unroll
        for (unsigned j = 0; j < 16; ++j) { const unsigned c = xb_ld(&bar[XB_XCNT(j)]); sum += c; cnt += (c > 0u) ? 1u : 0u; mine = (j == x) ? c : mine; }
        if (sum == G) break;
        __builtin_amdgcn_s_sleep(1);
        if ((++sp & 255u) == 0u) { if (xb_ld(&bar[XB_TMO])) break; if (sp > XB_SPIN_CAP) { atomicAdd(&bar[XB_TMO], 1u); break; } }
    }
    nloc = mine > 0u ? mine : 1u; nx = cnt > 0u ? cnt : 1u;
}

__device__ __forceinline__ void xcd_barrier(const XcdBarrier& b) {
    asm volatile("s_waitcnt vmcnt(0)" ::: "memory");
    __syncthreads();
    if (threadIdx.x == 0) {
        unsigned* bar = b.bar;
        __builtin_amdgcn_s_waitcnt(0);
        unsigned nloc = b.st[0], nx = b.st[1];
        if (nloc == 0u) { xcd_barrier_complete(bar, b.x, nloc, nx); b.st[0] = nloc; b.st[1] = nx; }
        const unsigned old = xb_add(&bar[XB_XSUB(b.x)], 1u);
        const unsigned gen = old / nloc;
        if (old + 1u == (gen + 1u) * nloc) {
            __builtin_amdgcn_fence(__ATOMIC_RELEASE, "agent");
            asm volatile("s_waitcnt vmcnt(0)" ::: "memory");
            const unsigned og = xb_add(&bar[XB_TOP], 1u);
            const unsigned tg = og / nx;
            if (og + 1u == (tg + 1u) * nx) xb_add(&bar[XB_TOPGEN], 1u);
            else XB_SPIN(xb_ld(&bar[XB_TOPGEN]) == tg, bar);
            __builtin_amdgcn_fence(__ATOMIC_ACQUIRE, "agent");
            xb_add(&bar[XB_XGEN(b.x)], 1u);
            asm volatile("s_waitcnt vmcnt(0)" ::: "memory");
        } else {
            XB_SPIN(xb_ld(&bar[XB_XGEN(b.x)]) == gen, bar);
            __builtin_amdgcn_fence(__ATOMIC_ACQUIRE, "agent");
            asm volatile("s_waitcnt vmcnt(0)" ::: "memory");
        }
    }
    __syncthreads();
}


namespace mk {
struct Ctx { LAS unsigned char* lds; int tid, lane, wave, G, bx; };

__device__ __forceinline__ void p_weights(const Ctx& c, const MKArgs& a) {
    LAS float* scr = (LAS float*)c.lds + c.wave * 64 * 33;
    for (int it = c.bx * 8 + c.wave; it < (c.G == 256 ? WI_IN : DEPTH * WI_LAYER); it += c.G * 8) wconv_item(it, a.in[10], a.in[11], a.in[29], a.in[30], a.ws, scr, c.lane);
    bf16_t* LW = (bf16_t*)(a.ws + WS_LW);
    for (int gid = c.bx * 512 + c.tid; gid < DEPTH * 2 * 4 * 2 * 64 * 64; gid += c.G * 512) {
        const int i = gid & 63, o = (gid >> 6) & 63, ty = (gid >> 12) & 1, nb = (gid >> 13) & 3, dir = (gid >> 15) & 1, l = gid >> 16;
        const float* src = ty == 0 ? a.in[24] : a.in[26];
        LW[gid] = (bf16_t)f2bf(src[((((size_t)l * 2 + dir) * 4 + nb) * 64 + i) * 64 + o]); }
}
__device__ __forceinline__ void p_weights_late(const Ctx& c, const MKArgs& a, int first_block, int it_lo, int it_hi) {
    if (c.bx < first_block) return;
    LAS float* scr = (LAS float*)c.lds + c.wave * 64 * 33;
    for (int it = it_lo + (c.bx - first_block) * 8 + c.wave; it < it_hi; it += (c.G - first_block) * 8) wconv_item(it, a.in[10], a.in[11], a.in[29], a.in[30], a.ws, scr, c.lane);
}
__device__ __forceinline__ void p_mod(const Ctx& c, const MKArgs& a, int l_lo, int l_hi, int first_block = 0) {
    LAS float* sc = (LAS float*)(c.lds + 67584); LAS float* red = sc + 3 * D;
    const float* cvec = a.in[1]; const float* cctx = a.in[3]; const float* ada_w = a.in[4]; const float* ada_b = a.in[5]; float* MOD = (float*)(a.ws + WS_MOD);
    for (int i = c.tid; i < 3 * D; i += 512) { const int cd = i / D, k = i % D; const float v = cd < 2 ? cvec[cd * D + k] : cctx[k]; sc[i] = v / (1.0f + expf(-v)); }
    __syncthreads();
    for (int item = l_lo * 96 + (c.bx - first_block); c.bx >= first_block && item < l_hi * 96; item += c.G - first_block) {
        const int l = item / 96, n = (item % 96) * 64 + c.lane;
        const float* w = ada_w + (size_t)l * D * 6 * D + (size_t)(128 * c.wave) * 6 * D + n;
        float a0 = 0.f, a1 = 0.f, a2 = 0.f;
#pragma unroll 32
        for (int k = 0; k < 128; ++k) { const float wv = w[(size_t)k * 6 * D]; const int kk = 128 * c.wave + k; a0 += sc[kk] * wv; a1 += sc[D + kk] * wv; a2 += sc[2 * D + kk] * wv; }
        red[(c.wave * 3 + 0) * 64 + c.lane] = a0; red[(c.wave * 3 + 1) * 64 + c.lane] = a1; red[(c.wave * 3 + 2) * 64 + c.lane] = a2;
        __syncthreads();
        if (c.tid < 192) { const int cd = c.tid >> 6, ln = c.tid & 63; float s = ada_b[l * 6 * D + (item % 96) * 64 + ln];
#pragma unroll
            for (int w8 = 0; w8 < 8; ++w8) s += red[(w8 * 3 + cd) * 64 + ln];
            MOD[(size_t)(l * 3 + cd) * 6 * D + (item % 96) * 64 + ln] = s; }
        __syncthreads();
    }
}
__device__ __forceinline__ void p_filt_h2(const Ctx& c, const MKArgs& a, int l_lo, int l_hi, int first_block = 0) {
    LAS float* z = (LAS float*)(c.lds + 90112); LAS float* h1 = z + 8 * 36;
    const float* w1 = a.in[14]; const float* b1 = a.in[15]; const float* w2 = a.in[16]; const float* b2 = a.in[17]; const float* freq = a.in[19]; float* H2 = (float*)(a.ws + WS_H2);
    const int pl = c.tid >> 6, j = c.tid & 63;
    float W1c[33], W2c[64], b1v = 0.f, b2v = 0.f, f0 = 0.f, f1 = 0.f; int lcur = -1;
    for (int item = l_lo * (FPOS / 8) + (c.bx - first_block); c.bx >= first_block && item < l_hi * (FPOS / 8); item += c.G - first_block) {
        const int l = item / (FPOS / 8), p0 = (item % (FPOS / 8)) * 8, p = p0 + pl;
        if (l != lcur) { lcur = l;
#pragma unroll
            for (int i = 0; i < 33; ++i) W1c[i] = w1[l * 33 * 64 + i * 64 + j];
#pragma unroll
            for (int i = 0; i < 64; ++i) W2c[i] = w2[l * 64 * 64 + i * 64 + j];
            b1v = b1[l * 64 + j]; b2v = b2[l * 64 + j]; f0 = freq[(l * 2 + 0) * 64 + j]; f1 = freq[(l * 2 + 1) * 64 + j]; }
        const float t = p < SEQ ? (float)p / (float)SEQ : (float)(p - SEQ) / (float)CTXL;
        if (j < 33) { float v; if (j == 0) v = t; else { const int bnd = j <= 16 ? j : j - 16; float s, cs; sincospif(2.0f * t * (float)bnd, &s, &cs); v = j <= 16 ? cs : s; } z[pl * 36 + j] = v; }
        __syncthreads();
        float acc = b1v;
#pragma unroll
        for (int i4 = 0; i4 < 8; ++i4) { const f32x4 zv = *(const LAS f32x4*)(z + pl * 36 + 4 * i4); acc += zv[0] * W1c[4 * i4] + zv[1] * W1c[4 * i4 + 1] + zv[2] * W1c[4 * i4 + 2] + zv[3] * W1c[4 * i4 + 3]; }
        acc += z[pl * 36 + 32] * W1c[32];
        h1[pl * 64 + j] = sinf(f0 * acc);
        __syncthreads();
        float a2 = b2v;
#pragma unroll
        for (int i4 = 0; i4 < 16; ++i4) { const f32x4 hv = *(const LAS f32x4*)(h1 + pl * 64 + 4 * i4); a2 += hv[0] * W2c[4 * i4] + hv[1] * W2c[4 * i4 + 1] + hv[2] * W2c[4 * i4 + 2] + hv[3] * W2c[4 * i4 + 3]; }
        H2[((size_t)l * FPOS + p) * 64 + j] = sinf(f1 * a2);
    }
    __syncthreads();
}
__device__ __forceinline__ void p_filt_k(const Ctx& c, const MKArgs& a, int l, bool with_ctx, int first_block = 0) {
    const int half = c.tid >> 8, t256 = c.tid & 255;
    LAS float* hs = (LAS float*)(c.lds + half * 34816); LAS float* wsm = hs + 64 * 68;
    const float* H2l = (const float*)(a.ws + WS_H2) + (size_t)l * FPOS * 64; const float* w3l = a.in[18] + (size_t)l * 64 * 1024;
    bf16_t* KFB = (bf16_t*)(a.ws + WS_KF); float* KFC = (float*)(a.ws + WS_KFC);
    const int nlat = (SEQ / 64) * 16, total = nlat + (with_ctx ? (CTXL / 64) * 16 : 0);
    if (c.bx < first_block) return;
    for (int it0 = 2 * (c.bx - first_block); it0 < total; it0 += 2 * (c.G - first_block)) {
        const int item = it0 + half; const bool live = item < total; int bxi = live ? item : 0;
        const bool isctx = bxi >= nlat; if (isctx) bxi -= nlat;
        const int L = isctx ? CTXL : SEQ; const int pt = bxi / 16, ct = bxi % 16, p0 = pt * 64, c0 = ct * 64;
        const float* Hs = H2l + (size_t)(isctx ? SEQ : 0) * 64;
        __syncthreads();
        { float hv_[16], wv_[16];
#pragma unroll
          for (int i16 = 0; i16 < 16; ++i16) { const int i = t256 + 256 * i16, r = i >> 6, cc = i & 63; hv_[i16] = Hs[(size_t)(p0 + r) * 64 + cc]; wv_[i16] = w3l[r * 1024 + c0 + cc]; }
#pragma unroll
          for (int i16 = 0; i16 < 16; ++i16) { const int i = t256 + 256 * i16, r = i >> 6, cc = i & 63; hs[cc * 68 + r] = hv_[i16]; wsm[r * 68 + cc] = wv_[i16]; } }
        __syncthreads();
        const int tx = t256 & 15, ty = t256 >> 4;
        float acc[4][4];
#pragma unroll
        for (int x = 0; x < 4; ++x)
#pragma unroll
            for (int y = 0; y < 4; ++y) acc[x][y] = 0.f;
#pragma unroll 8
        for (int j = 0; j < 64; ++j) {
            const f32x4 hv = *(const LAS f32x4*)(hs + j * 68 + 4 * tx), wv = *(const LAS f32x4*)(wsm + j * 68 + 4 * ty);
#pragma unroll
            for (int x = 0; x < 4; ++x)
#pragma unroll
                for (int y = 0; y < 4; ++y) acc[x][y] += hv[x] * wv[y];
        }
        if (live) {
#pragma unroll
            for (int y = 0; y < 4; ++y) { const int col = c0 + 4 * ty + y, ch = col & 255;
                const float d0 = 15.350567286626973f, d1 = 3.0701134573253946f; const float delta = d0 + (d1 - d0) * ((float)ch / 255.0f);
                f32x4 o;
#pragma unroll
                for (int x = 0; x < 4; ++x) { const float t = (float)(p0 + 4 * tx + x) / (float)L; o[x] = acc[x][y] * expf(-t * delta); }
                if (isctx) *(f32x4*)(KFC + (size_t)col * L + p0 + 4 * tx) = o;
                else { u32x2 w; w.x = pg8::cvt_pk_bf16(o[0], o[1]); w.y = pg8::cvt_pk_bf16(o[2], o[3]); *(u32x2*)(KFB + (size_t)col * L + p0 + 4 * tx) = w; } }
        }
    }
    __syncthreads();
}
__device__ __forceinline__ void p_rownorm0(const Ctx& c, const MKArgs& a) {
    const float* x = a.in[0]; const float* ctx = a.in[2]; const float* g = a.in[6]; const float* MOD0 = (const float*)(a.ws + WS_MOD); bf16_t* H = (bf16_t*)(a.ws + WS_H);
    const int lane = c.lane;
    for (int row0 = 2 * (c.bx * 8 + c.wave); row0 < MT; row0 += 2 * c.G * 8) {
        f32x4 v[2][4]; float ss[2] = {0.f, 0.f}; int cond[2];
#pragma unroll
        for (int r = 0; r < 2; ++r) { const int row = row0 + r; const bool isctx = row >= NLAT; cond[r] = isctx ? 2 : row / SEQ;
            const float* xr = isctx ? ctx + (size_t)(row - NLAT) * D : x + (size_t)row * D;
#pragma unroll
            for (int j = 0; j < 4; ++j) v[r][j] = __builtin_nontemporal_load((const f32x4*)(xr + 4 * lane + 256 * j)); }
#pragma unroll
        for (int r = 0; r < 2; ++r)
#pragma unroll
            for (int j = 0; j < 4; ++j) ss[r] += v[r][j][0] * v[r][j][0] + v[r][j][1] * v[r][j][1] + v[r][j][2] * v[r][j][2] + v[r][j][3] * v[r][j][3];
#pragma unroll
        for (int o = 1; o < 64; o <<= 1) { ss[0] += __shfl_xor(ss[0], o); ss[1] += __shfl_xor(ss[1], o); }
#pragma unroll
        for (int r = 0; r < 2; ++r) { const float rinv = 1.0f / sqrtf(ss[r] * (1.0f / D) + 1e-6f);
            const float* sh = MOD0 + (size_t)cond[r] * 6 * D; const float* sc = sh + D;
#pragma unroll
            for (int j = 0; j < 4; ++j) { const int col = 4 * lane + 256 * j; const f32x4 gv = *(const f32x4*)(g + col), scv = *(const f32x4*)(sc + col), shv = *(const f32x4*)(sh + col);
                float o[4];
#pragma unroll
                for (int e = 0; e < 4; ++e) o[e] = v[r][j][e] * rinv * gv[e] * (1.0f + scv[e]) + shv[e];
                u32x2 w; w.x = pg8::cvt_pk_bf16(o[0], o[1]); w.y = pg8::cvt_pk_bf16(o[2], o[3]); *(u32x2*)(H + (size_t)(row0 + r) * D + col) = w; } }
    }
}
__device__ __forceinline__ void p_rowpass(const Ctx& c, const bf16_t* Y, const float* xin_lat, const float* xin_ctx, float* xout_lat, float* xout_ctx, const float* g_post, const float* modp, int gate_idx,
                                          const float* g_next, const float* modn, int nidx, bf16_t* H, int nrows) {
    LAS float* VA = (LAS float*)c.lds; LAS float* VB = VA + 3 * D; LAS float* VC = VB + 3 * D;
    __syncthreads();
    for (int i = c.tid; i < 3 * D; i += 512) { const int cd = i / D, col = i % D;
        VA[i] = modp[(size_t)cd * 6 * D + gate_idx * D + col] * g_post[col];
        if (g_next) { VB[i] = g_next[col] * (1.0f + modn[(size_t)cd * 6 * D + (nidx + 1) * D + col]); VC[i] = modn[(size_t)cd * 6 * D + nidx * D + col]; } }
    __syncthreads();
    const int lane = c.lane;
    constexpr int NR = 2;
    for (int row0 = NR * (c.bx * 8 + c.wave); row0 < nrows; row0 += NR * c.G * 8) {
        float y[NR][4][4]; f32x4 xv[NR][4]; float ss[NR]; int cond[NR]; float* xo[NR];
#pragma unroll
        for (int r = 0; r < NR; ++r) { ss[r] = 0.f; const int row = row0 + r; const bool isctx = row >= NLAT; cond[r] = isctx ? 2 : row / SEQ;
            const float* xi = isctx ? xin_ctx + (size_t)(row - NLAT) * D : xin_lat + (size_t)row * D;
            xo[r] = isctx ? xout_ctx + (size_t)(row - NLAT) * D : xout_lat + (size_t)row * D;
#pragma unroll
            for (int j = 0; j < 4; ++j) { const u32x2 w = __builtin_nontemporal_load((const u32x2*)(Y + (size_t)row * D + 4 * lane + 256 * j)); xv[r][j] = __builtin_nontemporal_load((const f32x4*)(xi + 4 * lane + 256 * j));
                y[r][j][0] = bf2f(w.x & 0xffffu); y[r][j][1] = bf2f(w.x >> 16); y[r][j][2] = bf2f(w.y & 0xffffu); y[r][j][3] = bf2f(w.y >> 16); } }
#pragma unroll
        for (int r = 0; r < NR; ++r)
#pragma unroll
            for (int j = 0; j < 4; ++j) ss[r] += y[r][j][0] * y[r][j][0] + y[r][j][1] * y[r][j][1] + y[r][j][2] * y[r][j][2] + y[r][j][3] * y[r][j][3];
#pragma unroll
        for (int o = 1; o < 64; o <<= 1) {
#pragma unroll
            for (int r = 0; r < NR; ++r) ss[r] += __shfl_xor(ss[r], o); }
        float s2[NR];
#pragma unroll
        for (int r = 0; r < NR; ++r) { s2[r] = 0.f; const float rinv = 1.0f / sqrtf(ss[r] * (1.0f / D) + 1e-6f);
#pragma unroll
            for (int j = 0; j < 4; ++j) { const int col = 4 * lane + 256 * j; const f32x4 av = *(const LAS f32x4*)(VA + cond[r] * D + col);
#pragma unroll
                for (int e = 0; e < 4; ++e) { xv[r][j][e] += av[e] * (y[r][j][e] * rinv); s2[r] += xv[r][j][e] * xv[r][j][e]; }
                __builtin_nontemporal_store(xv[r][j], (f32x4*)(xo[r] + col)); } }
        if (g_next) {
#pragma unroll
            for (int o = 1; o < 64; o <<= 1) {
#pragma unroll
                for (int r = 0; r < NR; ++r) s2[r] += __shfl_xor(s2[r], o); }
#pragma unroll
            for (int r = 0; r < NR; ++r) { const float r2 = 1.0f / sqrtf(s2[r] * (1.0f / D) + 1e-6f);
#pragma unroll
                for (int j = 0; j < 4; ++j) { const int col = 4 * lane + 256 * j; const f32x4 bv = *(const LAS f32x4*)(VB + cond[r] * D + col), cv = *(const LAS f32x4*)(VC + cond[r] * D + col);
                    u32x2 w; w.x = pg8::cvt_pk_bf16(xv[r][j][0] * r2 * bv[0] + cv[0], xv[r][j][1] * r2 * bv[1] + cv[1]); w.y = pg8::cvt_pk_bf16(xv[r][j][2] * r2 * bv[2] + cv[2], xv[r][j][3] * r2 * bv[3] + cv[3]);
                    *(u32x2*)(H + (size_t)(row0 + r) * D + col) = w; } }
        }
    }
    __syncthreads();
}
__device__ __forceinline__ void p_hy_transpose(const Ctx& c, const bf16_t* YHT, bf16_t* YMIX) {
    constexpr int PITCH = 272;
    for (int item = c.bx; item < NLAT / 128; item += c.G) {
        const int tok0 = item * 128;
        __syncthreads();
        { u32x4 v[8];
#pragma unroll
          for (int i = 0; i < 8; ++i) { const int e = c.tid + 512 * i, ch = e >> 4, pc = e & 15; v[i] = *(const u32x4*)(YHT + (size_t)ch * MT + tok0 + 8 * pc); }
#pragma unroll
          for (int i = 0; i < 8; ++i) { const int e = c.tid + 512 * i, ch = e >> 4, pc = e & 15; *(LAS u32x4*)(c.lds + ch * PITCH + pc * 16) = v[i]; } }
        __syncthreads();
        const int tok = c.tid >> 2, qt = c.tid & 3;
#pragma unroll
        for (int s8 = 0; s8 < 8; ++s8) { const int ch0 = 64 * qt + 8 * s8; unsigned h[8];
#pragma unroll
            for (int j = 0; j < 8; ++j) h[j] = *(const LAS bf16_t*)(c.lds + (ch0 + j) * PITCH + tok * 2);
            u32x4 o; o.x = h[0] | (h[1] << 16); o.y = h[2] | (h[3] << 16); o.z = h[4] | (h[5] << 16); o.w = h[6] | (h[7] << 16);
            *(u32x4*)(YMIX + (size_t)(tok0 + tok) * D + ch0) = o; }
    }
    __syncthreads();
}
__device__ __forceinline__ float conv3_at(const bf16_t* rowp, int s, int Lseq, float w0, float w1, float w2, float bias) {
    float v = bias + w1 * bf2f(rowp[s]);
    if (s > 0) v += w0 * bf2f(rowp[s - 1]);
    if (s + 1 < Lseq) v += w2 * bf2f(rowp[s + 1]);
    return v;
}
__device__ __forceinline__ void hy_ctx_unit(const Ctx& cx, int c, const bf16_t* PTV, const float* KFC, const float* cw, const float* cb, const float* hbias, bf16_t* YMIX) {
    LAS float* zin = (LAS float*)cx.lds; LAS float* kc = zin + 512; LAS float* red = kc + 512;
    const int tid = cx.tid, b = tid >> 8, t = tid & 255, lane = tid & 63, wave = tid >> 6;
    const bf16_t* base = PTV + NLAT + b * CTXL;
    float zcur = conv3_at(base + (size_t)c * MT, t, CTXL, cw[c], cw[768 + c], cw[1536 + c], cb[c]);
    for (int order = 0; order < 2; ++order) {
        __syncthreads();
        zin[b * 256 + t] = zcur;
        const float* kf = KFC + (size_t)((order * 2 + 0) * 256 + c) * CTXL; const float* kb = KFC + (size_t)((order * 2 + 1) * 256 + c) * CTXL;
        float kv = 0.f; if (tid >= 1) { const int d = tid - 256; kv = d >= 0 ? kf[d] : kb[-d]; } kc[tid] = kv;
        const float s = wave_sum(fabsf(kv)); if (lane == 0) red[wave] = s;
        __syncthreads();
        float tot = 0.f;
#pragma unroll
        for (int i = 0; i < 8; ++i) tot += red[i];
        float acc = 0.f;
        for (int s2 = 0; s2 < 256; ++s2) acc += kc[t - s2 + 256] * zin[b * 256 + s2];
        const int grow = (order == 0 ? 256 : 512) + c;
        const float gate = conv3_at(base + (size_t)grow * MT, t, CTXL, cw[grow], cw[768 + grow], cw[1536 + grow], cb[grow]);
        zcur = gate * (acc / tot + hbias[order * 256 + c] * zcur);
    }
    YMIX[(size_t)(NLAT + b * CTXL + t) * D + c] = (bf16_t)f2bf(zcur);
    __syncthreads();
}
}

__global__ void __launch_bounds__(512, 2) mk_fwd(MKArgs a) {
    extern __shared__ __attribute__((aligned(16))) unsigned char lds_raw[];
    cg::grid_group grid = cg::this_grid();
    mk::Ctx c; c.lds = (LAS unsigned char*)lds_raw; c.tid = threadIdx.x; c.lane = c.tid & 63; c.wave = __builtin_amdgcn_readfirstlane(c.tid >> 6); c.G = gridDim.x; c.bx = blockIdx.x;
#define FRESH() do { c.tid = opaque_i(threadIdx.x); c.lane = c.tid & 63; c.wave = __builtin_amdgcn_readfirstlane(c.tid >> 6); } while (0)
    unsigned char* ws = a.ws; float* out = a.out;
    bf16_t* Win_t = (bf16_t*)(ws + WS_WIN); bf16_t* Wout_t = (bf16_t*)(ws + WS_WOUT); bf16_t* Wgu_t = (bf16_t*)(ws + WS_WGU); bf16_t* Wdn_t = (bf16_t*)(ws + WS_WDN);
    float* MOD = (float*)(ws + WS_MOD); float* XC = (float*)(ws + WS_XC);
    bf16_t* H = (bf16_t*)(ws + WS_H); bf16_t* Y = (bf16_t*)(ws + WS_Y); bf16_t* PTV = (bf16_t*)(ws + WS_PTV); bf16_t* QKL = (bf16_t*)(ws + WS_QKL); bf16_t* ACT = (bf16_t*)(ws + WS_ACT);
    bf16_t* YMIX = (bf16_t*)(ws + WS_YMIX); fft::spec_t* KFS = (fft::spec_t*)(ws + WS_H); f32x2* HSCR = (f32x2*)(ws + WS_KF);
    const int lo = a.ph_lo, hi = a.ph_hi;
    unsigned* barw = (unsigned*)(ws + WS_CTL);
    if (lo > hi) grid.sync();
    if (c.tid < 16) ((LAS unsigned*)(c.lds + MK_LDS_BYTES - 64))[c.tid] = 0u;
    __syncthreads();
    XcdBarrier xbar; xbar.bar = barw; xbar.x = 0; xbar.st = (volatile LAS unsigned*)(c.lds + MK_LDS_BYTES - 64);
    if (hi - lo > 1) xbar = xcd_barrier_post(barw, (volatile LAS unsigned*)(c.lds + MK_LDS_BYTES - 64));
    pg8::Epi E;
#define IN(k) (lo <= (k) && (k) < hi)
#define SEAM(k) do { if (IN(k) && IN((k) + 1)) xcd_barrier(xbar); } while (0)
#ifndef MK_DUP
#define MK_DUP 0
#endif
#ifndef MK_DUP2
#define MK_DUP2 0
#endif
#ifndef MK_DUPN
#define MK_DUPN 1
#endif
#define REP2(b) for (int rep2_ = 0; rep2_ <= (int)((l == 1) && (((unsigned)(MK_DUP2) >> (b)) & 1u)) * MK_DUPN; ++rep2_)
#define REP(k) for (int rep_ = 0; rep_ <= (int)(((unsigned)(MK_DUP) >> (k)) & 1u); ++rep_)
    if (IN(0)) REP(0) { FRESH(); mk::p_weights(c, a); __syncthreads(); mk::p_mod(c, a, 0, DEPTH); mk::p_filt_h2(c, a, 0, (c.G == 256) ? 1 : DEPTH); }
    SEAM(0);
#ifdef MK_XSYNC
    if (lo == 0 && hi == NPHASE) for (int i_ = 0; i_ < MK_XSYNC; ++i_) xcd_barrier(xbar);
#endif
    if (IN(1)) REP(1) { FRESH();
#pragma unroll 1
        for (int stg = 0; stg < 2; ++stg) { if ((stg ^ ((c.bx >> 3) & 1)) == 0) mk::p_rownorm0(c, a); else mk::p_filt_k(c, a, 0, true); } }
    SEAM(1);
#pragma unroll 1
    for (int l = 0; l < DEPTH; ++l) {
        const int pb = 2 + 9 * l; const bool lastl = (l == DEPTH - 1);
        const float* modl = MOD + (size_t)l * 3 * 6 * D;
        const int nrows = lastl ? NLAT : MT;
        if (IN(pb + 0)) REP(pb + 0) {
            pg8::Sched S; const bf16_t* W = Win_t + (size_t)l * INW * D;
            const bf16_t* Hin = (l == 0) ? H : YMIX;
            S.ph.s0 = pg8::GSeg{W, Hin, PTV, NPTV / 256, MT / 256, MT, 0}; S.ph.s1 = pg8::GSeg{Hin, W + (size_t)NPTV * D, QKL, MT / 256, NQKL / 256, NQKL, 0};
            S.ph.n0 = (NPTV / 256) * (MT / 256); S.ph.total = S.ph.n0 + (MT / 256) * (NQKL / 256); S.ph.K = D; S.ph.pad = 0; S.G = c.G; S.c = c.bx;
            pg8::gemm_phase(c.lds, S, E);
            if (l == 0 && c.G == 256) { FRESH(); mk::p_weights_late(c, a, 150, WI_IN, WI_LAYER); }
        }
        SEAM(pb + 0);
        if (IN(pb + 1)) REP(pb + 1) {
            const bf16_t* KF = (const bf16_t*)(ws + WS_KF);
            const int rot = (c.bx >> 3) % 3;
#pragma unroll 1
            for (int stg = 0; stg < 3; ++stg) { const int which = (stg + rot) % 3;
                __syncthreads();
                if (which == 0) {
                    REP2(0) for (int u = (l == 0 || c.G != 256) ? c.bx : (c.bx >= 16 ? FEARLY + c.bx - 16 : 512); u < 512; u += c.G)     { const int order = u >> 8, ch = u & 255;
                        fft::filter_unit(c.lds, KF + (size_t)((order * 2 + 0) * 256 + ch) * SEQ, KF + (size_t)((order * 2 + 1) * 256 + ch) * SEQ, KFS + ((size_t)order * 256 + ch) * 2 * SEQ); }
                } else if (which == 1) {
                    na::Params np{QKL, PTV + (size_t)768 * MT, a.in[21] + (size_t)l * 8 * 15 * 31, YMIX}; const int nunits = lastl ? 512 : 544;
                    REP2(1) { for (int u = c.bx; u < 512; u += c.G) na::latent_unit(c.lds, np, u
#ifdef MK_NA_PM
                            , (rep2_ < (int)((l == 1) && ((MK_DUP2 >> 1) & 1u)) * MK_DUPN) ? MK_NA_PM : 0
#endif
                            );
                        if (nunits > 512) for (int u = c.bx - 8; u >= 0 && u < 32; u += c.G) na::ctx_unit(c.lds, np, u); }
                } else {
                    lru::Params lp{QKL, (const bf16_t*)(ws + WS_LW) + (size_t)l * 2 * 4 * 2 * 64 * 64, a.in[22] + (size_t)l * 4 * 256, a.in[23] + (size_t)l * 256, a.in[25] + (size_t)l * 512, a.in[27] + (size_t)l * 512,
                                    a.in[28] + (size_t)l * 512, (f32x2*)(ws + WS_AGG), YMIX};
                    REP2(2) for (int su = c.bx; su < 264; su += c.G) lru::super_unit<false>(c.lds, lp, su);
                }
            }
            if (!lastl) { __syncthreads(); FRESH();
                for (int u = c.bx; u < 256; u += c.G) mk::hy_ctx_unit(c, u, PTV, (const float*)(ws + WS_KFC), a.in[12] + (size_t)l * 3 * 768, a.in[13] + (size_t)l * 768, a.in[20] + (size_t)l * 512, YMIX); }
        }
        SEAM(pb + 1);
        if (IN(pb + 2)) REP(pb + 2) {
            unsigned* Zs = (unsigned*)HSCR + (size_t)c.bx * SEQ; unsigned* Rs = (unsigned*)HSCR + (size_t)(256 + c.bx) * SEQ;
            REP2(3) for (int u = c.bx; u < 256; u += c.G) { const int ch = (c.G == 256) ? (u & 7) * 32 + (u >> 3) : u;
                fft::hyena_unit(c.lds, ch, PTV, KFS + (size_t)ch * 2 * SEQ, (size_t)256 * 2 * SEQ, a.in[12] + (size_t)l * 3 * 768, a.in[13] + (size_t)l * 768, a.in[20] + (size_t)l * 512, Zs, Rs, (bf16_t*)(ws + WS_YHT)); }
        }
        SEAM(pb + 2);
        if (IN(pb + 3)) REP(pb + 3) {
#pragma unroll 1
            for (int stg = 0; stg < 2; ++stg) { const int which = stg ^ ((c.bx >> 3) & 1);
                __syncthreads();
                if (which == 0) { FRESH(); mk::p_hy_transpose(c, (const bf16_t*)(ws + WS_YHT), YMIX); }
                else {
                    lru::Params lp{QKL, (const bf16_t*)(ws + WS_LW) + (size_t)l * 2 * 4 * 2 * 64 * 64, a.in[22] + (size_t)l * 4 * 256, a.in[23] + (size_t)l * 256, a.in[25] + (size_t)l * 512, a.in[27] + (size_t)l * 512,
                                    a.in[28] + (size_t)l * 512, (f32x2*)(ws + WS_AGG), YMIX};
                    REP2(4) for (int su = c.bx; su < (lastl ? 256 : 264); su += c.G) lru::super_unit<true>(c.lds, lp, su);
                }
            }
        }
        SEAM(pb + 3);
        if (IN(pb + 4)) REP(pb + 4) {
            pg8::Sched S; const int nMt = (lastl ? NLAT : MT) / 256; S.ph.s0 = pg8::GSeg{YMIX, Wout_t + (size_t)l * D * D, Y, nMt, D / 256, D, 0}; S.ph.s1 = S.ph.s0; S.ph.n0 = S.ph.total = nMt * (D / 256); S.ph.K = D; S.ph.pad = 0; S.G = c.G; S.c = c.bx;
            pg8::gemm_phase(c.lds, S, E);
            if (l == 0 && c.G == 256) { FRESH(); mk::p_weights_late(c, a, 8, WI_LAYER, DEPTH * WI_LAYER); __syncthreads(); mk::p_filt_h2(c, a, 1, DEPTH, 8); }
        }
        SEAM(pb + 4);
        if (IN(pb + 5)) { FRESH();
#ifdef MK_DUP_RP
            if (l == 1) mk::p_rowpass(c, YMIX, a.in[0], XC, (float*)(ws + WS_PTV), (float*)(ws + WS_PTV) + (size_t)NLAT * D, a.in[7] + (size_t)l * D, modl, 2, a.in[8] + (size_t)l * D, modl, 3, (bf16_t*)(ws + WS_KF), NLAT);
#endif
            mk::p_rowpass(c, Y, l == 0 ? a.in[0] : out, l == 0 ? a.in[2] : XC, out, XC, a.in[7] + (size_t)l * D, modl, 2, a.in[8] + (size_t)l * D, modl, 3, H, nrows);
            if (!lastl && c.G != 256) mk::p_filt_k(c, a, l + 1, false);
        }
        SEAM(pb + 5);
        if (IN(pb + 6)) REP(pb + 6) {
            pg8::Sched S; const int nMt = (lastl ? NLAT : MT) / 256; S.ph.s0 = pg8::GSeg{H, Wgu_t + (size_t)l * 2 * DFF * D, ACT, nMt, 2 * DFF / 256, DFF, 1}; S.ph.s1 = S.ph.s0; S.ph.n0 = S.ph.total = nMt * (2 * DFF / 256); S.ph.K = D; S.ph.pad = 0; S.G = c.G; S.c = c.bx;
            pg8::gemm_phase(c.lds, S, E);
            if (!lastl && c.G == 256) { FRESH(); mk::p_filt_k(c, a, l + 1, false, 44); }
        }
        SEAM(pb + 6);
        if (IN(pb + 7)) REP(pb + 7) {
            pg8::Sched S; const int nMt = (lastl ? NLAT : MT) / 256; S.ph.s0 = pg8::GSeg{ACT, Wdn_t + (size_t)l * D * DFF, Y, nMt, D / 256, D, 0}; S.ph.s1 = S.ph.s0; S.ph.n0 = S.ph.total = nMt * (D / 256); S.ph.K = DFF; S.ph.pad = 0; S.G = c.G; S.c = c.bx;
            pg8::gemm_phase(c.lds, S, E);
            if (!lastl && c.G == 256 && c.bx >= 8) {
                const bf16_t* KF = (const bf16_t*)(ws + WS_KF);
                for (int u = 2 * (c.bx - 8); u < 2 * (c.bx - 8) + 2; ++u) { const int order = u >> 8, ch = u & 255;
                    fft::filter_unit(c.lds, KF + (size_t)((order * 2 + 0) * 256 + ch) * SEQ, KF + (size_t)((order * 2 + 1) * 256 + ch) * SEQ, KFS + ((size_t)order * 256 + ch) * 2 * SEQ); }
            }
        }
        SEAM(pb + 7);
        if (IN(pb + 8)) { FRESH();
            mk::p_rowpass(c, Y, out, XC, out, XC, a.in[9] + (size_t)l * D, modl, 5, lastl ? (const float*)nullptr : a.in[6] + (size_t)(l + 1) * D, lastl ? modl : modl + 3 * 6 * D, 0, YMIX, nrows);
        }
        SEAM(pb + 8);
    }
#undef IN
#undef SEAM
#undef REP
#undef REP2
}

#ifndef MK_N_LAUNCHES
#define MK_N_LAUNCHES 1
#endif
extern "C" void kernel_launch(void* const* d_in, const int* in_sizes, int n_in, void* d_out, int out_size, void* d_ws, size_t ws_size, hipStream_t stream) {
    static int grid = 0;
    if (grid == 0) {
        if (n_in != 31 || in_sizes[0] != NLAT * D || out_size != NLAT * D || ws_size < WS_END) { fprintf(stderr, "kernel_launch: unexpected shapes (n_in %d, in0 %d, out %d, ws %zu)\n", n_in, n_in > 0 ? in_sizes[0] : -1, out_size, ws_size); grid = -1; return; }
        if (hipFuncSetAttribute((const void*)mk_fwd, hipFuncAttributeMaxDynamicSharedMemorySize, MK_LDS_BYTES) != hipSuccess) { fprintf(stderr, "kernel_launch: hipFuncSetAttribute failed\n"); grid = -1; return; }
        int dev = 0, cus = 0, per_cu = 0;
        hipGetDevice(&dev); hipDeviceGetAttribute(&cus, hipDeviceAttributeMultiprocessorCount, dev);
        hipOccupancyMaxActiveBlocksPerMultiprocessor(&per_cu, (const void*)mk_fwd, 512, MK_LDS_BYTES);
        if (per_cu < 1) { fprintf(stderr, "kernel_launch: occupancy query says %d workgroups per CU\n", per_cu); per_cu = 1; }
        grid = cus * per_cu; if (grid > 256) grid = 256;
        (void)hipGetLastError();
    }
    if (grid < 0) return;
    MKArgs a{};
    for (int i = 0; i < 31; ++i) a.in[i] = (const float*)d_in[i];
    a.out = (float*)d_out; a.ws = (unsigned char*)d_ws;
    if (MK_N_LAUNCHES == 1) {
        a.ph_lo = 0; a.ph_hi = NPHASE;
        if (hipMemsetAsync((char*)d_ws + WS_CTL, 0, XCD_BAR_WORDS * 4, stream) != hipSuccess) { fprintf(stderr, "kernel_launch: hipMemsetAsync of the barrier words failed\n"); return; }
        void* args[] = {&a};
        const hipError_t e = hipLaunchCooperativeKernel((const void*)mk_fwd, dim3(grid), dim3(512), args, MK_LDS_BYTES, stream);
        if (e != hipSuccess) fprintf(stderr, "kernel_launch: cooperative launch failed: %s (grid %d)\n", hipGetErrorString(e), grid);
    } else {
        for (int p = 0; p < NPHASE; ++p) { a.ph_lo = p; a.ph_hi = p + 1; hipLaunchKernelGGL(mk_fwd, dim3(grid), dim3(512), MK_LDS_BYTES, stream, a); }
    }
}
```

Baseline: 2.768 ms.

## Retune GEMM grouping, pipeline NA loads, use permlane scans, rebalance phase work

```diff
diff --git a/kernel.hip b/kernel.hip
--- a/kernel.hip
+++ b/kernel.hip
@@ -1,3 +1,4 @@
+#define MK_WGM4 16
 #include <hip/hip_runtime.h>
 #include <cstdio>
 #include <cstdint>
@@ -83,7 +84,12 @@
         const bf16_t* A = first ? ph.s0.A : ph.s1.A; const bf16_t* B = first ? ph.s0.B : ph.s1.B; bf16_t* C = first ? ph.s0.C : ph.s1.C;
         const int nM = first ? ph.s0.nM : ph.s1.nM, nN = first ? ph.s0.nN : ph.s1.nN;
         u.ldc = first ? ph.s0.ldc : ph.s1.ldc; u.epi = first ? ph.s0.epi : ph.s1.epi; u.C = C;
-        const int nig = WGM * nN, gid = wgid / nig, fm = gid * WGM, gsz = (nM - fm) < WGM ? (nM - fm) : WGM;
+#ifdef MK_WGM4
+        const int wgm = nN <= 4 ? MK_WGM4 : WGM;
+#else
+        const int wgm = WGM;
+#endif
+        const int nig = wgm * nN, gid = wgid / nig, fm = gid * wgm, gsz = (nM - fm) < wgm ? (nM - fm) : wgm;
         u.pm = fm + ((wgid % nig) % gsz); u.pn = (wgid % nig) / gsz;
         u.a = (const char*)A + (size_t)u.pm * BM * ph.K * 2; u.b = (const char*)B + (size_t)u.pn * BM * ph.K * 2;
         return true;
@@ -244,6 +250,7 @@
 constexpr int LDS_X_BYTES = XSLOTS * 8;
 constexpr int LDS_RED = LDS_X_BYTES;
 typedef LAS f32x2* xptr;
+__device__ __forceinline__ f32x2 ldx1(xptr X, int idx) { return *(volatile LAS f32x2*)(X + idx); }
 typedef unsigned spec_t;
 __device__ __forceinline__ unsigned pack_h2(float lo, float hi) { typedef _Float16 h2v __attribute__((ext_vector_type(2))); const h2v v = {(_Float16)lo, (_Float16)hi}; return __builtin_bit_cast(unsigned, v); }
 __device__ __forceinline__ f32x2 unpack_h2(unsigned w) { typedef _Float16 h2v __attribute__((ext_vector_type(2))); const h2v v = __builtin_bit_cast(h2v, w); return (f32x2){(float)v.x, (float)v.y}; }
@@ -296,7 +303,7 @@
     bar();
     { const int blk = tid >> 4, np = tid & 15, p0 = 560 * blk + np;
 #pragma unroll
-      for (int q = 0; q < 32; ++q) a[q] = X[p0 + 17 * q];
+      for (int q = 0; q < 32; ++q) a[q] = ldx1(X, p0 + 17 * q);
       dft<32, false>(a); twiddle<32, false>(a, expi(-(float)opaque(np) * (1.0f / 256.0f)));
 #pragma unroll
       for (int q = 0; q < 32; ++q) X[p0 + 17 * q] = a[q]; }
@@ -305,7 +312,7 @@
 __device__ __forceinline__ void inv21(xptr X, int tid, f32x2 (&a)[32]) {
     { const int blk = tid >> 4, np = tid & 15, p0 = 560 * blk + np;
 #pragma unroll
-      for (int q = 0; q < 32; ++q) a[q] = X[p0 + 17 * q];
+      for (int q = 0; q < 32; ++q) a[q] = ldx1(X, p0 + 17 * q);
       twiddle<32, true>(a, expi(-(float)opaque(np) * (1.0f / 256.0f))); dft<32, true>(a);
 #pragma unroll
       for (int q = 0; q < 32; ++q) X[p0 + 17 * q] = a[q]; }
@@ -328,7 +335,7 @@
         const int g = tid + 512 * gi, p0 = 17 * g + 16 * (g >> 5);
         f32x2 a[16];
 #pragma unroll
-        for (int q = 0; q < 16; ++q) a[q] = X[p0 + q];
+        for (int q = 0; q < 16; ++q) a[q] = ldx1(X, p0 + q);
         dft<16, false>(a);
         if (MODE == 0) {
 #pragma unroll
@@ -499,7 +506,7 @@
 #pragma unroll
             for (int ks = 0; ks < 2; ++ks) dc.Bf[ty][cc][ks] = *(const bf16x8*)(P.LW + ((((size_t)dir * 4 + n) * 2 + ty) * 64 + 32 * hf + 16 * cc + l15) * 64 + 32 * ks + 8 * kg);
 #pragma unroll
-    for (int cc = 0; cc < 2; ++cc) { dc.ba[cc] = P.ba[dir * 256 + lc.ch[cc]]; dc.bi[cc] = P.bi[dir * 256 + lc.ch[cc]]; dc.sp2[cc] = -8.0f * LOG2E * log1pf(expf(-P.lam[dir * 256 + lc.ch[cc]])); }
+    for (int cc = 0; cc < 2; ++cc) { dc.ba[cc] = -LOG2E * P.ba[dir * 256 + lc.ch[cc]]; dc.bi[cc] = -LOG2E * P.bi[dir * 256 + lc.ch[cc]]; dc.sp2[cc] = -8.0f * LOG2E * log1pf(expf(-P.lam[dir * 256 + lc.ch[cc]])); }
 }
 template <bool FINAL, int DIR>
 __device__ __forceinline__ void tile_dir(LAS unsigned char* lds, const LaneConst& lc, const DirConst& dc, int n, int lane, int ss, LAS bf16_t* Hs, float (&car)[2], float (&Pm)[2], float (&Qm)[2]) {
@@ -518,19 +525,26 @@
 #pragma unroll
         for (int rg = 0; rg < 4; ++rg) { const int r = 16 * ss + 4 * kg + rg;
             const float u = bf2f(UU[r * RS + ch]);
-            const float rgt = fsig(ar[rg] + dc.ba[cc]), igt = fsig(ai[rg] + dc.bi[cc]);
+            const float rgt = __builtin_amdgcn_rcpf(1.0f + __builtin_amdgcn_exp2f(ar[rg] + dc.ba[cc])), igt = __builtin_amdgcn_rcpf(1.0f + __builtin_amdgcn_exp2f(ai[rg] + dc.bi[cc]));
             const float x2 = rgt * dc.sp2[cc]; const float a = __builtin_amdgcn_exp2f(x2), a2 = a * a;
             av[rg] = a; bv[rg] = __builtin_amdgcn_sqrtf(fmaxf(1.0f - a2, 0.f)) * (igt * u); }
         float Pl = 1.f, Ql = 0.f;
 #pragma unroll
         for (int i = 0; i < 4; ++i) { const int rg = DIR == 0 ? i : 3 - i; Ql = av[rg] * Ql + bv[rg]; Pl *= av[rg]; }
-        const int pos = DIR == 0 ? kg : 3 - kg;
-        { const int src = DIR == 0 ? lane - 16 : lane + 16; const float Pp = __shfl(Pl, src), Qp = __shfl(Ql, src); if (pos >= 1) { Ql = Pl * Qp + Ql; Pl = Pl * Pp; } }
-        { const int src = DIR == 0 ? lane - 32 : lane + 32; const float Pp = __shfl(Pl, src), Qp = __shfl(Ql, src); if (pos >= 2) { Ql = Pl * Qp + Ql; Pl = Pl * Pp; } }
-        const int lastsrc = DIR == 0 ? l15 + 48 : l15;
-        const float Pt = __shfl(Pl, lastsrc), Qt = __shfl(Ql, lastsrc);
+        const bool odd = (kg & 1) != 0, second = DIR == 0 ? odd : !odd;
+        const auto sp = __builtin_amdgcn_permlane16_swap(__float_as_uint(Pl), __float_as_uint(Pl), false, false);
+        const auto sq = __builtin_amdgcn_permlane16_swap(__float_as_uint(Ql), __float_as_uint(Ql), false, false);
+        const float nbP = __uint_as_float(odd ? sp[0] : sp[1]), nbQ = __uint_as_float(odd ? sq[0] : sq[1]);
+        const float TP = Pl * nbP, TQ = second ? Pl * nbQ + Ql : nbP * Ql + nbQ;
+        const auto tp = __builtin_amdgcn_permlane32_swap(__float_as_uint(TP), __float_as_uint(TP), false, false);
+        const auto tq = __builtin_amdgcn_permlane32_swap(__float_as_uint(TQ), __float_as_uint(TQ), false, false);
+        const float PF = __uint_as_float(DIR == 0 ? tp[0] : tp[1]), QF = __uint_as_float(DIR == 0 ? tq[0] : tq[1]);
+        const float PS = __uint_as_float(DIR == 0 ? tp[1] : tp[0]), QS = __uint_as_float(DIR == 0 ? tq[1] : tq[0]);
+        const float Pt = PS * PF, Qt = PS * QF + QS;
         if (FINAL) {
-            const int src = DIR == 0 ? lane - 16 : lane + 16; float Pe = __shfl(Pl, src), Qe = __shfl(Ql, src); if (pos == 0) { Pe = 1.f; Qe = 0.f; }
+            const int pos = DIR == 0 ? kg : 3 - kg;
+            float Pe = 1.f, Qe = 0.f;
+            if (pos == 1) { Pe = nbP; Qe = nbQ; } else if (pos == 2) { Pe = PF; Qe = QF; } else if (pos == 3) { Pe = nbP * PF; Qe = nbP * QF + nbQ; }
             float h = Pe * car[cc] + Qe;
 #pragma unroll
             for (int i = 0; i < 4; ++i) { const int rg = DIR == 0 ? i : 3 - i; h = av[rg] * h + bv[rg]; Hs[(16 * ss + 4 * kg + rg) * RS + ch] = (bf16_t)pg8::cvt_pk_bf16(h, h); }
@@ -556,7 +570,7 @@
     }
 }
 template <bool FINAL>
-__device__ __forceinline__ void super_unit(LAS unsigned char* lds, const Params& P, int su) {
+__device__ __forceinline__ void super_unit(LAS unsigned char* lds, const Params& P, int su, int dmask = 0) {
     const int tid = opaque_i(threadIdx.x), lane = tid & 63, wid = tid >> 6, n = wid >> 1, hf = wid & 1, l15 = lane & 15, kg = lane >> 4;
     const bool isctx = su >= 256; const int b = isctx ? (su - 256) >> 2 : su >> 7, s = isctx ? ((su - 256) & 3) >> 1 : 2 + (su & 127), k0 = isctx ? (su - 256) & 3 : 2 * s, nchk = isctx ? 1 : 2;
     LAS float* CW = (LAS float*)(lds + CW_OFF); LAS float* CAR = (LAS float*)(lds + CAR_OFF);
@@ -628,13 +642,20 @@
                     for (int sx = 0; sx < 4; ++sx) { tile_dir<false, 0>(lds, lc, dc0, n, lane, sx, H0, c1_, p1_, q1_); tile_dir<false, 1>(lds, lc, dc1, n, lane, 3 - sx, H1, c2_, p2_, q2_); }
                     asm volatile("" :: "v"(p1_[0]), "v"(q1_[0]), "v"(p2_[1]), "v"(q2_[1])); }
 #endif
-#pragma unroll 1
-                for (int sx = 0; sx < 4; ++sx) { tile_dir<FINAL, 0>(lds, lc, dc0, n, lane, sx, H0, carF, PmF, QmF); tile_dir<FINAL, 1>(lds, lc, dc1, n, lane, 3 - sx, H1, carR, PmR, QmR); } }
+                if (!FINAL && dmask == 1) {
+#pragma unroll 1
+                    for (int sx = 0; sx < 4; ++sx) tile_dir<FINAL, 0>(lds, lc, dc0, n, lane, sx, H0, carF, PmF, QmF);
+                } else if (!FINAL && dmask == 2) {
+#pragma unroll 1
+                    for (int sx = 0; sx < 4; ++sx) tile_dir<FINAL, 1>(lds, lc, dc1, n, lane, 3 - sx, H1, carR, PmR, QmR);
+                } else {
+#pragma unroll 1
+                    for (int sx = 0; sx < 4; ++sx) { tile_dir<FINAL, 0>(lds, lc, dc0, n, lane, sx, H0, carF, PmF, QmF); tile_dir<FINAL, 1>(lds, lc, dc1, n, lane, 3 - sx, H1, carR, PmR, QmR); } } }
             if (FINAL) { car0[0] = carF[0]; car0[1] = carF[1]; }
             else {
 #pragma unroll
                 for (int cc = 0; cc < 2; ++cc) {
-                    if (kg == 0) { AGG64[(((size_t)b * NCH + k) * 2 + 0) * 256 + lc.ch[cc]] = (f32x2){PmF[cc], QmF[cc]}; AGG64[(((size_t)b * NCH + k) * 2 + 1) * 256 + lc.ch[cc]] = (f32x2){PmR[cc], QmR[cc]}; }
+                    if (kg == 0) { if (dmask != 2) AGG64[(((size_t)b * NCH + k) * 2 + 0) * 256 + lc.ch[cc]] = (f32x2){PmF[cc], QmF[cc]}; if (dmask != 1) AGG64[(((size_t)b * NCH + k) * 2 + 1) * 256 + lc.ch[cc]] = (f32x2){PmR[cc], QmR[cc]}; }
                     if (j == 0) { P0m[0][cc] = PmF[cc]; Q0m[0][cc] = QmF[cc]; P0m[1][cc] = PmR[cc]; Q0m[1][cc] = QmR[cc]; }
                     else if (kg == 0) {
                         AGG128[(((size_t)b * NSU + s) * 2 + 0) * 256 + lc.ch[cc]] = (f32x2){P0m[0][cc] * PmF[cc], PmF[cc] * Q0m[0][cc] + QmF[cc]};
@@ -661,8 +682,9 @@
 namespace na {
 constexpr float LOG2E = 1.4426950408889634f, QSCALE = 0.125f * LOG2E;
 constexpr int KC_OFF = 0, VC_OFF = 32768;
-constexpr int KL_OFF = 0, VL_OFF = 61440, RPB_OFF = 122880;
-constexpr int LDS_END = RPB_OFF + 15 * 32 * 4;
+constexpr int KL_OFF = 0, VL_OFF = 65536, RPB_OFF = 131072;
+constexpr int RPB_PITCH = 17;
+constexpr int LDS_END = RPB_OFF + 32 * RPB_PITCH * 4;
 static_assert(LDS_END <= 147456, "na LDS map");
 struct Params { const bf16_t* QKL; const bf16_t* VT; const float* rpb; bf16_t* YMIX; };
 
@@ -670,32 +692,43 @@
 template <bool LOCAL>
 __device__ __forceinline__ void chunk(LAS unsigned char* lds, RowState& st, const bf16x8 (&Qf)[2], int kbase, int kstride_pair, int vbase, int lane, int cq, int drbase, int kc0) {
     const int l15 = lane & 15, kg = lane >> 4;
+    const int kswz = ((l15 >> 2) << 1) | ((l15 >> 1) & 1);
     f32x4 S[8];
-#pragma unroll
-    for (int t = 0; t < 8; ++t) {
-        const int krow = LOCAL ? (kbase + (t >> 1) * kstride_pair + (t & 1) * 16 * 128) : (kbase + t * 16 * 128);
-        const int ka = krow + l15 * 128;
-        const bf16x8 k0 = *(const LAS bf16x8*)(lds + ka + (((0 + kg) ^ (l15 & 7)) << 4));
-        const bf16x8 k1 = *(const LAS bf16x8*)(lds + ka + (((4 + kg) ^ (l15 & 7)) << 4));
-        f32x4 s = (f32x4){0.f, 0.f, 0.f, 0.f};
-        s = __builtin_amdgcn_mfma_f32_16x16x32_bf16(k0, Qf[0], s, 0, 0, 0);
-        s = __builtin_amdgcn_mfma_f32_16x16x32_bf16(k1, Qf[1], s, 0, 0, 0);
-        S[t] = s;
-    }
-    int bidx[2][4];
+    bf16x8 kf[3][2][2];
+#define NA_KLOAD(slot, tp) do { _Pragma("unroll") for (int tt = 0; tt < 2; ++tt) { const int t_ = 2 * (tp) + tt; \
+            const int krow = LOCAL ? (KL_OFF + (((kbase + (t_ >> 1)) & 15) << 12)) : (kbase + (t_ >> 1) * 32 * 128); const int ka = krow + (8 * (l15 >> 2) + 4 * tt + (l15 & 3)) * 128; \
+            kf[slot][tt][0] = *(const LAS bf16x8*)(lds + ka + (((0 + kg) ^ kswz) << 4)); kf[slot][tt][1] = *(const LAS bf16x8*)(lds + ka + (((4 + kg) ^ kswz) << 4)); } } while (0)
+    NA_KLOAD(0, 0); NA_KLOAD(1, 1);
+    __builtin_amdgcn_sched_barrier(0);
+    float bias[2][4][4];
     if (LOCAL) {
         const int start = min(max(cq - 8, 0), GRIDW - 16);
 #pragma unroll
         for (int hh = 0; hh < 2; ++hh)
 #pragma unroll
-            for (int rg = 0; rg < 4; ++rg) { const int kcol = kc0 + 16 * hh + 4 * kg + rg; const bool valid = (kcol >= start) && (kcol < start + 16); bidx[hh][rg] = RPB_OFF + (drbase * 32 + (valid ? kcol - cq + 15 : 31)) * 4; }
-    }
+            for (int rg = 0; rg < 4; ++rg) { const int kcol = kc0 + 8 * kg + 4 * hh + rg; const bool valid = (kcol >= start) && (kcol < start + 16);
+                const LAS float* bp = (const LAS float*)(lds + RPB_OFF + ((valid ? kcol - cq + 15 : 31) * RPB_PITCH + drbase) * 4);
+#pragma unroll
+                for (int jr = 0; jr < 4; ++jr) bias[hh][rg][jr] = bp[jr]; }
+    }
+    __builtin_amdgcn_sched_barrier(0);
+#pragma unroll
+    for (int tp = 0; tp < 4; ++tp) {
+        if (tp + 2 < 4) NA_KLOAD((tp + 2) % 3, tp + 2);
+#pragma unroll
+        for (int tt = 0; tt < 2; ++tt) { f32x4 s = (f32x4){0.f, 0.f, 0.f, 0.f};
+            s = __builtin_amdgcn_mfma_f32_16x16x32_bf16(kf[tp % 3][tt][0], Qf[0], s, 0, 0, 0);
+            s = __builtin_amdgcn_mfma_f32_16x16x32_bf16(kf[tp % 3][tt][1], Qf[1], s, 0, 0, 0);
+            S[2 * tp + tt] = s; }
+        __builtin_amdgcn_sched_barrier(0);
+    }
+#undef NA_KLOAD
     float mx = -3.0e38f;
 #pragma unroll
     for (int t = 0; t < 8; ++t) {
         if (LOCAL) {
 #pragma unroll
-            for (int rg = 0; rg < 4; ++rg) S[t][rg] = __builtin_fmaf(S[t][rg], QSCALE, *(const LAS float*)(lds + bidx[t & 1][rg] + (t >> 1) * 128));
+            for (int rg = 0; rg < 4; ++rg) S[t][rg] = __builtin_fmaf(S[t][rg], QSCALE, bias[t & 1][rg][t >> 1]);
         }
         mx = fmaxf(mx, fmaxf(fmaxf(S[t][0], S[t][1]), fmaxf(S[t][2], S[t][3])));
     }
@@ -705,6 +738,10 @@
     st.m = mn; st.l *= alpha;
 #pragma unroll
     for (int dt = 0; dt < 4; ++dt) st.o[dt] *= alpha;
+    bf16x8 vfr[2][4];
+#define NA_VLOAD(slot, jj) do { const int vgb_ = LOCAL ? (VL_OFF + (((kbase + (jj)) & 15) << 12)) : (vbase + (jj) * 4096); _Pragma("unroll") for (int dt = 0; dt < 4; ++dt) { const int d = 16 * dt + l15; \
+            vfr[slot][dt] = *(const LAS bf16x8*)(lds + vgb_ + d * 64 + ((kg ^ ((0 - (d >> 2)) & 3)) << 4)); } } while (0)
+    NA_VLOAD(0, 0);
     float ls = 0.f;
 #pragma unroll
     for (int t = 0; t < 8; ++t)
@@ -715,23 +752,61 @@
     for (int j = 0; j < 4; ++j) {
         u32x4 pw; pw.x = pg8::cvt_pk_bf16(S[2 * j][0], S[2 * j][1]); pw.y = pg8::cvt_pk_bf16(S[2 * j][2], S[2 * j][3]); pw.z = pg8::cvt_pk_bf16(S[2 * j + 1][0], S[2 * j + 1][1]); pw.w = pg8::cvt_pk_bf16(S[2 * j + 1][2], S[2 * j + 1][3]);
         const bf16x8 Pf = __builtin_bit_cast(bf16x8, pw);
-        const int vgb = vbase + j * 4096;
-#pragma unroll
-        for (int dt = 0; dt < 4; ++dt) { const int d = 16 * dt + l15, x = 2 * ((d >> 2) & 3);
-            const u32x2 v0 = *(const LAS u32x2*)(lds + vgb + d * 64 + (((0 + kg) ^ x) << 3));
-            const u32x2 v1 = *(const LAS u32x2*)(lds + vgb + d * 64 + (((4 + kg) ^ x) << 3));
-            const u32x4 vw = (u32x4){v0.x, v0.y, v1.x, v1.y};
-            st.o[dt] = __builtin_amdgcn_mfma_f32_16x16x32_bf16(__builtin_bit_cast(bf16x8, vw), Pf, st.o[dt], 0, 0, 0); }
+        if (j + 1 < 4) NA_VLOAD((j + 1) & 1, j + 1);
+#pragma unroll
+        for (int dt = 0; dt < 4; ++dt) st.o[dt] = __builtin_amdgcn_mfma_f32_16x16x32_bf16(vfr[j & 1][dt], Pf, st.o[dt], 0, 0, 0);
+        __builtin_amdgcn_sched_barrier(0);
+    }
+#undef NA_VLOAD
+}
+__device__ __forceinline__ void smax_ctx(RowState& st, f32x4 (&S)[8], bf16x8 (&Pf)[4]) {
+    float mx = -3.0e38f;
+#pragma unroll
+    for (int t = 0; t < 8; ++t) mx = fmaxf(mx, fmaxf(fmaxf(S[t][0], S[t][1]), fmaxf(S[t][2], S[t][3])));
+    mx *= QSCALE;
+    mx = fmaxf(mx, __shfl_xor(mx, 16)); mx = fmaxf(mx, __shfl_xor(mx, 32));
+    const float mn = fmaxf(st.m, mx), alpha = __builtin_amdgcn_exp2f(st.m - mn);
+    st.m = mn; st.l *= alpha;
+#pragma unroll
+    for (int dt = 0; dt < 4; ++dt) st.o[dt] *= alpha;
+    float ls = 0.f;
+#pragma unroll
+    for (int t = 0; t < 8; ++t)
+#pragma unroll
+        for (int rg = 0; rg < 4; ++rg) { const float pp = __builtin_amdgcn_exp2f(__builtin_fmaf(S[t][rg], QSCALE, -mn)); S[t][rg] = pp; ls += pp; }
+    st.l += ls;
+#pragma unroll
+    for (int j = 0; j < 4; ++j) { u32x4 pw; pw.x = pg8::cvt_pk_bf16(S[2 * j][0], S[2 * j][1]); pw.y = pg8::cvt_pk_bf16(S[2 * j][2], S[2 * j][3]); pw.z = pg8::cvt_pk_bf16(S[2 * j + 1][0], S[2 * j + 1][1]); pw.w = pg8::cvt_pk_bf16(S[2 * j + 1][2], S[2 * j + 1][3]);
+        Pf[j] = __builtin_bit_cast(bf16x8, pw); }
+}
+__device__ __forceinline__ void chunk_ctx2(LAS unsigned char* lds, RowState& sa, RowState& sb, const bf16x8 (&Qa)[2], const bf16x8 (&Qb)[2], int kbase, int vbase, int lane) {
+    const int l15 = lane & 15, kg = lane >> 4, kswz = ((l15 >> 2) << 1) | ((l15 >> 1) & 1);
+    f32x4 Sa[8], Sb[8];
+#pragma unroll
+    for (int t = 0; t < 8; ++t) { const int ka = kbase + (t >> 1) * 32 * 128 + (8 * (l15 >> 2) + 4 * (t & 1) + (l15 & 3)) * 128;
+        const bf16x8 k0 = *(const LAS bf16x8*)(lds + ka + (((0 + kg) ^ kswz) << 4)), k1 = *(const LAS bf16x8*)(lds + ka + (((4 + kg) ^ kswz) << 4));
+        f32x4 s0 = (f32x4){0.f, 0.f, 0.f, 0.f}, s1 = s0;
+        s0 = __builtin_amdgcn_mfma_f32_16x16x32_bf16(k0, Qa[0], s0, 0, 0, 0); s1 = __builtin_amdgcn_mfma_f32_16x16x32_bf16(k0, Qb[0], s1, 0, 0, 0);
+        s0 = __builtin_amdgcn_mfma_f32_16x16x32_bf16(k1, Qa[1], s0, 0, 0, 0); s1 = __builtin_amdgcn_mfma_f32_16x16x32_bf16(k1, Qb[1], s1, 0, 0, 0);
+        Sa[t] = s0; Sb[t] = s1; if (t & 1) __builtin_amdgcn_sched_barrier(0); }
+    bf16x8 Pa[4], Pb[4];
+    smax_ctx(sa, Sa, Pa); smax_ctx(sb, Sb, Pb);
+#pragma unroll
+    for (int j = 0; j < 4; ++j) { const int vgb = vbase + j * 4096;
+#pragma unroll
+        for (int dt = 0; dt < 4; ++dt) { const int d = 16 * dt + l15;
+            const bf16x8 vf = *(const LAS bf16x8*)(lds + vgb + d * 64 + ((kg ^ ((0 - (d >> 2)) & 3)) << 4));
+            sa.o[dt] = __builtin_amdgcn_mfma_f32_16x16x32_bf16(vf, Pa[j], sa.o[dt], 0, 0, 0); sb.o[dt] = __builtin_amdgcn_mfma_f32_16x16x32_bf16(vf, Pb[j], sb.o[dt], 0, 0, 0); }
     }
 }
 __device__ __forceinline__ void glds16(const void* g, LAS unsigned char* l) { __builtin_amdgcn_global_load_lds((const unsigned*)g, (LAS unsigned*)l, 16, 0, 0); }
 __device__ __forceinline__ void stage_ctx(LAS unsigned char* lds, const Params& P, int b, int h) {
     const int tids = opaque_i(threadIdx.x), wv = __builtin_amdgcn_readfirstlane(tids >> 6), lane = tids & 63;
 #pragma unroll
-    for (int it = 0; it < 4; ++it) { const int e = (it * 8 + wv) * 64 + lane, key = e >> 3, c = (e & 7) ^ (key & 7);
+    for (int it = 0; it < 4; ++it) { const int e = (it * 8 + wv) * 64 + lane, key = e >> 3, c = (e & 7) ^ ((((key >> 3) & 3) << 1) | ((key >> 1) & 1));
         glds16(P.QKL + (size_t)(NLAT + b * CTXL + key) * NQKL + 512 + h * 64 + 8 * c, lds + KC_OFF + (it * 8 + wv) * 1024); }
 #pragma unroll
-    for (int it = 0; it < 4; ++it) { const int e = (it * 8 + wv) * 64 + lane, g32 = e >> 8, d = (e >> 2) & 63, j8l = (e & 3) ^ ((d >> 2) & 3);
+    for (int it = 0; it < 4; ++it) { const int e = (it * 8 + wv) * 64 + lane, g32 = e >> 8, d = (e >> 2) & 63, j8l = (e & 3) ^ ((0 - (d >> 2)) & 3);
         glds16(P.VT + (size_t)(h * 64 + d) * MT + NLAT + b * CTXL + 32 * g32 + 8 * j8l, lds + VC_OFF + (it * 8 + wv) * 1024); }
 }
 __device__ __forceinline__ void load_q(const Params& P, int row, int h, int lane, bf16x8 (&Qf)[2]) {
@@ -750,50 +825,68 @@
     for (int dt = 0; dt < 4; ++dt) st.o[dt] = (f32x4){0.f, 0.f, 0.f, 0.f};
     st.m = -1.0e30f; st.l = 0.f;
 }
+__device__ __forceinline__ void stage_rows(LAS unsigned char* lds, const Params& P, int b, int h, int kc0, int Rlo, int Rhi, int wv, int lane) {
+#pragma unroll
+    for (int i = 0; i < 4; ++i) { const int R = Rlo + i;
+        if (R <= Rhi) {
+            if (wv < 4) { const int e = wv * 64 + lane, col = e >> 3, c = (e & 7) ^ ((((col >> 3) & 3) << 1) | ((col >> 1) & 1));
+                glds16(P.QKL + (size_t)(b * SEQ + R * GRIDW + kc0 + col) * NQKL + 512 + h * 64 + 8 * c, lds + KL_OFF + (R & 15) * 4096 + wv * 1024); }
+            else { const int e = (wv - 4) * 64 + lane, d = (e >> 2) & 63, j8 = (e & 3) ^ ((0 - (d >> 2)) & 3);
+                glds16(P.VT + (size_t)(h * 64 + d) * MT + b * SEQ + R * GRIDW + kc0 + 8 * j8, lds + VL_OFF + (R & 15) * 4096 + (wv - 4) * 1024); } } }
+}
 __device__ __forceinline__ void latent_unit(LAS unsigned char* lds, const Params& P, int u, int pm = 0) {
     const int b = u >> 8, h = (u >> 5) & 7, n = (u >> 3) & 3, rr = u & 7, r0 = 32 * rr;
     const int tid = opaque_i(threadIdx.x), lane = tid & 63, w = tid >> 6, l15 = lane & 15;
     const int kc0 = n == 0 ? 0 : (n == 1 ? 8 : (n == 2 ? 24 : 32)), cq = 16 * n + l15;
     __syncthreads();
     stage_ctx(lds, P, b, h);
-    __syncthreads();
-    RowState st[4]; bf16x8 Qf[2][2];
+    for (int e = tid; e < 15 * 32; e += 512) { const int dr = e >> 5, dc = e & 31; *(LAS float*)(lds + RPB_OFF + (dc * RPB_PITCH + dr) * 4) = dc < 31 ? P.rpb[(h * 15 + dr) * 31 + dc] * LOG2E : -1.0e30f; }
+    __syncthreads();
+    RowState st[4]; bf16x8 Qf[2][2], Qn[2][2];
+    load_q(P, b * SEQ + (r0 + w) * GRIDW + cq, h, lane, Qf[0]); load_q(P, b * SEQ + (r0 + 8 + w) * GRIDW + cq, h, lane, Qf[1]);
+    init_row(st[0]); init_row(st[1]);
+    load_q(P, b * SEQ + (r0 + 16 + w) * GRIDW + cq, h, lane, Qn[0]); load_q(P, b * SEQ + (r0 + 24 + w) * GRIDW + cq, h, lane, Qn[1]);
+#pragma unroll 1
+    for (int cc = 0; cc < 2; ++cc) {
+#ifdef MK_NA_PM
+        if (pm & 2) continue;
+#endif
+        chunk_ctx2(lds, st[0], st[1], Qf[0], Qf[1], KC_OFF + cc * 128 * 128, VC_OFF + cc * 4 * 4096, lane); }
     load_q(P, b * SEQ + (r0 + w) * GRIDW + cq, h, lane, Qf[0]);
-#pragma unroll
-    for (int g = 0; g < 4; ++g) { init_row(st[g]);
-        load_q(P, b * SEQ + (r0 + 8 * ((g + 1) & 3) + w) * GRIDW + cq, h, lane, Qf[(g + 1) & 1]);
+    init_row(st[2]); init_row(st[3]);
+#pragma unroll 1
+    for (int cc = 0; cc < 2; ++cc) {
+#ifdef MK_NA_PM
+        if (pm & 2) continue;
+#endif
+        chunk_ctx2(lds, st[2], st[3], Qn[0], Qn[1], KC_OFF + cc * 128 * 128, VC_OFF + cc * 4 * 4096, lane); }
+    __syncthreads();
+    const int wv = __builtin_amdgcn_readfirstlane(tid >> 6);
+    int staged;
+    { const int L0 = min(max(r0 - 4, 0), GROWS - 8), H0 = min(max(r0 + 3, 0), GROWS - 8) + 3;
+      for (int R = L0; R <= H0; R += 4) stage_rows(lds, P, b, h, kc0, R, min(R + 3, H0), wv, lane);
+      staged = H0; }
+    __syncthreads();
+#pragma unroll
+    for (int g = 0; g < 4; ++g) {
+        const int rg0 = r0 + 8 * g;
+        const int r = rg0 + w, rs = min(max(rg0 + wv - 4, 0), GROWS - 8), row = b * SEQ + r * GRIDW + cq;
+        const int rs7 = min(max(rg0 + 3, 0), GROWS - 8), rs7n = min(max(rg0 + 11, 0), GROWS - 8);
 #pragma unroll 1
         for (int cc = 0; cc < 2; ++cc) {
+            const int Hn = cc == 0 ? rs7 + 7 : (g < 3 ? rs7n + 3 : staged);
+            if (Hn > staged) {
 #ifdef MK_NA_PM
-            if (pm & 2) continue;
-#endif
-            chunk<false>(lds, st[g], Qf[g & 1], KC_OFF + cc * 128 * 128, 0, VC_OFF + cc * 4 * 4096, lane, 0, 0, 0); } }
-    __syncthreads();
-    for (int e = tid; e < 15 * 32; e += 512) { const int dr = e >> 5, dc = e & 31; *(LAS float*)(lds + RPB_OFF + e * 4) = dc < 31 ? P.rpb[(h * 15 + dr) * 31 + dc] * LOG2E : -1.0e30f; }
-#pragma unroll
-    for (int g = 0; g < 4; ++g) {
-        const int rg0 = r0 + 8 * g, lo = max(rg0 - 4, 0), hi = min(rg0 + 10, GROWS - 1), nrows = hi - lo + 1;
-        if (g > 0) __syncthreads();
-        { const int wv = __builtin_amdgcn_readfirstlane(tid >> 6);
-          for (int it = 0; it < nrows / 2; ++it) { const int e = (it * 8 + wv) * 64 + lane, key = e >> 3, kr = key >> 5, col = key & 31, c = (e & 7) ^ (key & 7);
-              glds16(P.QKL + (size_t)(b * SEQ + (lo + kr) * GRIDW + kc0 + col) * NQKL + 512 + h * 64 + 8 * c, lds + KL_OFF + (it * 8 + wv) * 1024); }
-          for (int it = 0; it < nrows / 2; ++it) { const int e = (it * 8 + wv) * 64 + lane, kr = e >> 8, d = (e >> 2) & 63, j8 = (e & 3) ^ ((d >> 2) & 3);
-              glds16(P.VT + (size_t)(h * 64 + d) * MT + b * SEQ + (lo + kr) * GRIDW + kc0 + 8 * j8, lds + VL_OFF + (it * 8 + wv) * 1024); }
-          if (nrows & 1) {
-              const int it = nrows / 2;
-              if (wv < 4) { const int e = (it * 8 + wv) * 64 + lane, key = e >> 3, kr = key >> 5, col = key & 31, c = (e & 7) ^ (key & 7);
-                  glds16(P.QKL + (size_t)(b * SEQ + (lo + kr) * GRIDW + kc0 + col) * NQKL + 512 + h * 64 + 8 * c, lds + KL_OFF + (it * 8 + wv) * 1024);
-                  const int e2 = e, kr2 = e2 >> 8, d = (e2 >> 2) & 63, j8 = (e2 & 3) ^ ((d >> 2) & 3);
-                  glds16(P.VT + (size_t)(h * 64 + d) * MT + b * SEQ + (lo + kr2) * GRIDW + kc0 + 8 * j8, lds + VL_OFF + (it * 8 + wv) * 1024); } } }
-        __syncthreads();
-        const int r = rg0 + w, rs = min(max(r - 4, 0), GROWS - 8), row = b * SEQ + r * GRIDW + cq;
-        if (g < 3) load_q(P, b * SEQ + (r0 + 8 * (g + 1) + w) * GRIDW + cq, h, lane, Qf[(g + 1) & 1]);
-#pragma unroll 1
-        for (int cc = 0; cc < 2; ++cc) { const int krel = rs - lo + 4 * cc;
+                if (!(pm & 8))
+#endif
+                stage_rows(lds, P, b, h, kc0, staged + 1, Hn, wv, lane); staged = Hn; }
+            if (cc == 0 && g < 3) load_q(P, b * SEQ + (r0 + 8 * (g + 1) + w) * GRIDW + cq, h, lane, Qf[(g + 1) & 1]);
 #ifdef MK_NA_PM
-            if (pm & 4) continue;
-#endif
-            chunk<true>(lds, st[g], Qf[g & 1], KL_OFF + krel * 32 * 128, 32 * 128, VL_OFF + krel * 4096, lane, cq, rs + 4 * cc - r + 7, kc0); }
+            if (!(pm & 4))
+#endif
+            chunk<true>(lds, st[g], Qf[g & 1], rs + 4 * cc, 0, 0, lane, cq, rs + 4 * cc - r + 7, kc0);
+            __syncthreads();
+        }
         finish_row(P, st[g], row, h, lane);
     }
 }
@@ -897,7 +990,7 @@
     for (int gid = c.bx * 512 + c.tid; gid < DEPTH * 2 * 4 * 2 * 64 * 64; gid += c.G * 512) {
         const int i = gid & 63, o = (gid >> 6) & 63, ty = (gid >> 12) & 1, nb = (gid >> 13) & 3, dir = (gid >> 15) & 1, l = gid >> 16;
         const float* src = ty == 0 ? a.in[24] : a.in[26];
-        LW[gid] = (bf16_t)f2bf(src[((((size_t)l * 2 + dir) * 4 + nb) * 64 + i) * 64 + o]); }
+        LW[gid] = (bf16_t)f2bf(-1.4426950408889634f * src[((((size_t)l * 2 + dir) * 4 + nb) * 64 + i) * 64 + o]); }
 }
 __device__ __forceinline__ void p_weights_late(const Ctx& c, const MKArgs& a, int first_block, int it_lo, int it_hi) {
     if (c.bx < first_block) return;
@@ -953,48 +1046,66 @@
     }
     __syncthreads();
 }
+__device__ __forceinline__ unsigned filt_lo2(float a0, float a1, unsigned ph) { return pg8::cvt_pk_bf16(a0 - __uint_as_float(ph << 16), a1 - __uint_as_float(ph & 0xffff0000u)); }
+__device__ __forceinline__ void filt_split8(const f32x4& x0, const f32x4& x1, bf16x8& hi, bf16x8& lo) {
+    u32x4 h, lw;
+    h.x = pg8::cvt_pk_bf16(x0[0], x0[1]); h.y = pg8::cvt_pk_bf16(x0[2], x0[3]); h.z = pg8::cvt_pk_bf16(x1[0], x1[1]); h.w = pg8::cvt_pk_bf16(x1[2], x1[3]);
+    lw.x = filt_lo2(x0[0], x0[1], h.x); lw.y = filt_lo2(x0[2], x0[3], h.y); lw.z = filt_lo2(x1[0], x1[1], h.z); lw.w = filt_lo2(x1[2], x1[3], h.w);
+    hi = __builtin_bit_cast(bf16x8, h); lo = __builtin_bit_cast(bf16x8, lw);
+}
 __device__ __forceinline__ void p_filt_k(const Ctx& c, const MKArgs& a, int l, bool with_ctx, int first_block = 0) {
-    const int half = c.tid >> 8, t256 = c.tid & 255;
-    LAS float* hs = (LAS float*)(c.lds + half * 34816); LAS float* wsm = hs + 64 * 68;
+    if (c.bx < first_block) return;
     const float* H2l = (const float*)(a.ws + WS_H2) + (size_t)l * FPOS * 64; const float* w3l = a.in[18] + (size_t)l * 64 * 1024;
     bf16_t* KFB = (bf16_t*)(a.ws + WS_KF); float* KFC = (float*)(a.ws + WS_KFC);
-    const int nlat = (SEQ / 64) * 16, total = nlat + (with_ctx ? (CTXL / 64) * 16 : 0);
-    if (c.bx < first_block) return;
-    for (int it0 = 2 * (c.bx - first_block); it0 < total; it0 += 2 * (c.G - first_block)) {
-        const int item = it0 + half; const bool live = item < total; int bxi = live ? item : 0;
-        const bool isctx = bxi >= nlat; if (isctx) bxi -= nlat;
-        const int L = isctx ? CTXL : SEQ; const int pt = bxi / 16, ct = bxi % 16, p0 = pt * 64, c0 = ct * 64;
-        const float* Hs = H2l + (size_t)(isctx ? SEQ : 0) * 64;
-        __syncthreads();
-        { float hv_[16], wv_[16];
-#pragma unroll
-          for (int i16 = 0; i16 < 16; ++i16) { const int i = t256 + 256 * i16, r = i >> 6, cc = i & 63; hv_[i16] = Hs[(size_t)(p0 + r) * 64 + cc]; wv_[i16] = w3l[r * 1024 + c0 + cc]; }
-#pragma unroll
-          for (int i16 = 0; i16 < 16; ++i16) { const int i = t256 + 256 * i16, r = i >> 6, cc = i & 63; hs[cc * 68 + r] = hv_[i16]; wsm[r * 68 + cc] = wv_[i16]; } }
-        __syncthreads();
-        const int tx = t256 & 15, ty = t256 >> 4;
-        float acc[4][4];
-#pragma unroll
-        for (int x = 0; x < 4; ++x)
-#pragma unroll
-            for (int y = 0; y < 4; ++y) acc[x][y] = 0.f;
-#pragma unroll 8
-        for (int j = 0; j < 64; ++j) {
-            const f32x4 hv = *(const LAS f32x4*)(hs + j * 68 + 4 * tx), wv = *(const LAS f32x4*)(wsm + j * 68 + 4 * ty);
-#pragma unroll
-            for (int x = 0; x < 4; ++x)
-#pragma unroll
-                for (int y = 0; y < 4; ++y) acc[x][y] += hv[x] * wv[y];
-        }
-        if (live) {
-#pragma unroll
-            for (int y = 0; y < 4; ++y) { const int col = c0 + 4 * ty + y, ch = col & 255;
-                const float d0 = 15.350567286626973f, d1 = 3.0701134573253946f; const float delta = d0 + (d1 - d0) * ((float)ch / 255.0f);
+    const int lane = c.lane, l15 = lane & 15, kg = lane >> 4;
+    const int W = (c.bx - first_block) * 8 + c.wave, npg = ((c.G - first_block) * 8) >> 4, cg = W & 15, pg = W >> 4;
+    const int ntile = (SEQ + (with_ctx ? CTXL : 0)) / 16;
+    if (pg < npg) {
+        const int c0 = cg * 64;
+        bf16x8 Bh[4][2], Bl[4][2]; float dl[4];
+#pragma unroll
+        for (int ct = 0; ct < 4; ++ct) {
+#pragma unroll
+            for (int ks = 0; ks < 2; ++ks) { f32x4 w0, w1;
+                const float* wp = w3l + (size_t)(32 * ks + 8 * kg) * 1024 + c0 + 16 * ct + l15; asm volatile("" : "+v"(wp));
+#pragma unroll
+                for (int i = 0; i < 4; ++i) { w0[i] = *wp; wp += 1024; asm volatile("" : "+v"(wp)); }
+#pragma unroll
+                for (int i = 0; i < 4; ++i) { w1[i] = *wp; wp += 1024; asm volatile("" : "+v"(wp)); }
+                filt_split8(w0, w1, Bh[ct][ks], Bl[ct][ks]); }
+            const int ch = (c0 + 16 * ct + l15) & 255; const float d0 = 15.350567286626973f, d1 = 3.0701134573253946f;
+            dl[ct] = -1.4426950408889634f * (d0 + (d1 - d0) * ((float)ch / 255.0f)); }
+        f32x4 xa[2][2];
+        int pt = pg;
+        if (pt < ntile) {
+#pragma unroll
+            for (int ks = 0; ks < 2; ++ks)
+#pragma unroll
+                for (int hf = 0; hf < 2; ++hf) xa[ks][hf] = *(const f32x4*)(H2l + (size_t)(pt * 16 + l15) * 64 + 32 * ks + 8 * kg + 4 * hf); }
+#pragma unroll 1
+        for (; pt < ntile; pt += npg) {
+            bf16x8 Ah[2], Al[2];
+#pragma unroll
+            for (int ks = 0; ks < 2; ++ks) filt_split8(xa[ks][0], xa[ks][1], Ah[ks], Al[ks]);
+            if (pt + npg < ntile) {
+#pragma unroll
+                for (int ks = 0; ks < 2; ++ks)
+#pragma unroll
+                    for (int hf = 0; hf < 2; ++hf) xa[ks][hf] = *(const f32x4*)(H2l + (size_t)((pt + npg) * 16 + l15) * 64 + 32 * ks + 8 * kg + 4 * hf); }
+            const int p0 = pt * 16; const bool isctx = p0 >= SEQ; const int pb = (isctx ? p0 - SEQ : p0) + 4 * kg; const float invL = isctx ? 1.0f / (float)CTXL : 1.0f / (float)SEQ;
+#pragma unroll
+            for (int ct = 0; ct < 4; ++ct) {
+                f32x4 acc = (f32x4){0.f, 0.f, 0.f, 0.f};
+#pragma unroll
+                for (int ks = 0; ks < 2; ++ks) { acc = __builtin_amdgcn_mfma_f32_16x16x32_bf16(Al[ks], Bh[ct][ks], acc, 0, 0, 0); acc = __builtin_amdgcn_mfma_f32_16x16x32_bf16(Ah[ks], Bl[ct][ks], acc, 0, 0, 0);
+                    acc = __builtin_amdgcn_mfma_f32_16x16x32_bf16(Ah[ks], Bh[ct][ks], acc, 0, 0, 0); }
+                const int col = c0 + 16 * ct + l15;
                 f32x4 o;
 #pragma unroll
-                for (int x = 0; x < 4; ++x) { const float t = (float)(p0 + 4 * tx + x) / (float)L; o[x] = acc[x][y] * expf(-t * delta); }
-                if (isctx) *(f32x4*)(KFC + (size_t)col * L + p0 + 4 * tx) = o;
-                else { u32x2 w; w.x = pg8::cvt_pk_bf16(o[0], o[1]); w.y = pg8::cvt_pk_bf16(o[2], o[3]); *(u32x2*)(KFB + (size_t)col * L + p0 + 4 * tx) = w; } }
+                for (int r = 0; r < 4; ++r) o[r] = acc[r] * __builtin_amdgcn_exp2f((float)(pb + r) * invL * dl[ct]);
+                if (isctx) *(f32x4*)(KFC + (size_t)col * CTXL + pb) = o;
+                else { u32x2 w; w.x = pg8::cvt_pk_bf16(o[0], o[1]); w.y = pg8::cvt_pk_bf16(o[2], o[3]); *(u32x2*)(KFB + (size_t)col * SEQ + pb) = w; }
+            }
         }
     }
     __syncthreads();
@@ -1027,7 +1138,7 @@
     }
 }
 __device__ __forceinline__ void p_rowpass(const Ctx& c, const bf16_t* Y, const float* xin_lat, const float* xin_ctx, float* xout_lat, float* xout_ctx, const float* g_post, const float* modp, int gate_idx,
-                                          const float* g_next, const float* modn, int nidx, bf16_t* H, int nrows) {
+                                          const float* g_next, const float* modn, int nidx, bf16_t* H, int nrows, bool xin_bf, bool xout_bf) {
     LAS float* VA = (LAS float*)c.lds; LAS float* VB = VA + 3 * D; LAS float* VC = VB + 3 * D;
     __syncthreads();
     for (int i = c.tid; i < 3 * D; i += 512) { const int cd = i / D, col = i % D;
@@ -1042,9 +1153,16 @@
         for (int r = 0; r < NR; ++r) { ss[r] = 0.f; const int row = row0 + r; const bool isctx = row >= NLAT; cond[r] = isctx ? 2 : row / SEQ;
             const float* xi = isctx ? xin_ctx + (size_t)(row - NLAT) * D : xin_lat + (size_t)row * D;
             xo[r] = isctx ? xout_ctx + (size_t)(row - NLAT) * D : xout_lat + (size_t)row * D;
-#pragma unroll
-            for (int j = 0; j < 4; ++j) { const u32x2 w = __builtin_nontemporal_load((const u32x2*)(Y + (size_t)row * D + 4 * lane + 256 * j)); xv[r][j] = __builtin_nontemporal_load((const f32x4*)(xi + 4 * lane + 256 * j));
-                y[r][j][0] = bf2f(w.x & 0xffffu); y[r][j][1] = bf2f(w.x >> 16); y[r][j][2] = bf2f(w.y & 0xffffu); y[r][j][3] = bf2f(w.y >> 16); } }
+            if (xin_bf && !isctx) {
+#pragma unroll
+                for (int j = 0; j < 4; ++j) { const u32x2 w = __builtin_nontemporal_load((const u32x2*)(Y + (size_t)row * D + 4 * lane + 256 * j)); const u32x2 xw = __builtin_nontemporal_load((const u32x2*)((const bf16_t*)xi + 4 * lane + 256 * j));
+                    xv[r][j][0] = bf2f(xw.x & 0xffffu); xv[r][j][1] = bf2f(xw.x >> 16); xv[r][j][2] = bf2f(xw.y & 0xffffu); xv[r][j][3] = bf2f(xw.y >> 16);
+                    y[r][j][0] = bf2f(w.x & 0xffffu); y[r][j][1] = bf2f(w.x >> 16); y[r][j][2] = bf2f(w.y & 0xffffu); y[r][j][3] = bf2f(w.y >> 16); }
+            } else {
+#pragma unroll
+                for (int j = 0; j < 4; ++j) { const u32x2 w = __builtin_nontemporal_load((const u32x2*)(Y + (size_t)row * D + 4 * lane + 256 * j)); xv[r][j] = __builtin_nontemporal_load((const f32x4*)(xi + 4 * lane + 256 * j));
+                    y[r][j][0] = bf2f(w.x & 0xffffu); y[r][j][1] = bf2f(w.x >> 16); y[r][j][2] = bf2f(w.y & 0xffffu); y[r][j][3] = bf2f(w.y >> 16); }
+            } }
 #pragma unroll
         for (int r = 0; r < NR; ++r)
 #pragma unroll
@@ -1060,7 +1178,8 @@
             for (int j = 0; j < 4; ++j) { const int col = 4 * lane + 256 * j; const f32x4 av = *(const LAS f32x4*)(VA + cond[r] * D + col);
 #pragma unroll
                 for (int e = 0; e < 4; ++e) { xv[r][j][e] += av[e] * (y[r][j][e] * rinv); s2[r] += xv[r][j][e] * xv[r][j][e]; }
-                __builtin_nontemporal_store(xv[r][j], (f32x4*)(xo[r] + col)); } }
+                if (xout_bf && cond[r] != 2) { u32x2 xw; xw.x = pg8::cvt_pk_bf16(xv[r][j][0], xv[r][j][1]); xw.y = pg8::cvt_pk_bf16(xv[r][j][2], xv[r][j][3]); __builtin_nontemporal_store(xw, (u32x2*)((bf16_t*)xo[r] + col)); }
+                else __builtin_nontemporal_store(xv[r][j], (f32x4*)(xo[r] + col)); } }
         if (g_next) {
 #pragma unroll
             for (int o = 1; o < 64; o <<= 1) {
@@ -1076,9 +1195,10 @@
     }
     __syncthreads();
 }
-__device__ __forceinline__ void p_hy_transpose(const Ctx& c, const bf16_t* YHT, bf16_t* YMIX) {
+__device__ __forceinline__ void p_hy_transpose(const Ctx& c, const bf16_t* YHT, bf16_t* YMIX, bool shift8) {
     constexpr int PITCH = 272;
-    for (int item = c.bx; item < NLAT / 128; item += c.G) {
+    const bool sh = shift8 && c.G == 256;
+    for (int item = sh ? (c.bx < 8 ? NLAT : (c.bx < 16 ? c.bx - 8 : c.bx)) : c.bx; item < NLAT / 128; item += (sh ? (item < 8 ? 8 : NLAT) : c.G)) {
         const int tok0 = item * 128;
         __syncthreads();
         { u32x4 v[8];
@@ -1104,8 +1224,9 @@
     return v;
 }
 __device__ __forceinline__ void hy_ctx_unit(const Ctx& cx, int c, const bf16_t* PTV, const float* KFC, const float* cw, const float* cb, const float* hbias, bf16_t* YMIX) {
-    LAS float* zin = (LAS float*)cx.lds; LAS float* kc = zin + 512; LAS float* red = kc + 512;
+    LAS float* zin = (LAS float*)cx.lds; LAS float* kc = zin + 512; LAS float* red = kc + 512; LAS float* part = red + 16;
     const int tid = cx.tid, b = tid >> 8, t = tid & 255, lane = tid & 63, wave = tid >> 6;
+    const int og = 4 * (tid & 127), sq = tid >> 7, b2 = og >> 8, t2 = og & 255;
     const bf16_t* base = PTV + NLAT + b * CTXL;
     float zcur = conv3_at(base + (size_t)c * MT, t, CTXL, cw[c], cw[768 + c], cw[1536 + c], cb[c]);
     for (int order = 0; order < 2; ++order) {
@@ -1118,8 +1239,19 @@
         float tot = 0.f;
 #pragma unroll
         for (int i = 0; i < 8; ++i) tot += red[i];
-        float acc = 0.f;
-        for (int s2 = 0; s2 < 256; ++s2) acc += kc[t - s2 + 256] * zin[b * 256 + s2];
+        {   f32x4 a4 = (f32x4){0.f, 0.f, 0.f, 0.f};
+#pragma unroll 4
+            for (int s2 = 64 * sq; s2 < 64 * sq + 64; s2 += 4) {
+                const f32x4 z4 = *(const LAS f32x4*)(zin + b2 * 256 + s2);
+                const f32x4 k0 = *(const LAS f32x4*)(kc + t2 - s2 + 252), k1 = *(const LAS f32x4*)(kc + t2 - s2 + 256);
+                const float k8[8] = {k0[0], k0[1], k0[2], k0[3], k1[0], k1[1], k1[2], k1[3]};
+#pragma unroll
+                for (int i = 0; i < 4; ++i)
+#pragma unroll
+                    for (int j = 0; j < 4; ++j) a4[i] += k8[4 + i - j] * z4[j]; }
+            *(LAS f32x4*)(part + sq * 512 + og) = a4; }
+        __syncthreads();
+        const float acc = (part[tid] + part[512 + tid]) + (part[1024 + tid] + part[1536 + tid]);
         const int grow = (order == 0 ? 256 : 512) + c;
         const float gate = conv3_at(base + (size_t)grow * MT, t, CTXL, cw[grow], cw[768 + grow], cw[1536 + grow], cb[grow]);
         zcur = gate * (acc / tot + hbias[order * 256 + c] * zcur);
@@ -1190,7 +1322,7 @@
             for (int stg = 0; stg < 3; ++stg) { const int which = (stg + rot) % 3;
                 __syncthreads();
                 if (which == 0) {
-                    REP2(0) for (int u = (l == 0 || c.G != 256) ? c.bx : (c.bx >= 16 ? FEARLY + c.bx - 16 : 512); u < 512; u += c.G)     { const int order = u >> 8, ch = u & 255;
+                    REP2(0) for (int u = (l == 0 || c.G != 256) ? c.bx : 512; u < 512; u += c.G)     { const int order = u >> 8, ch = u & 255;
                         fft::filter_unit(c.lds, KF + (size_t)((order * 2 + 0) * 256 + ch) * SEQ, KF + (size_t)((order * 2 + 1) * 256 + ch) * SEQ, KFS + ((size_t)order * 256 + ch) * 2 * SEQ); }
                 } else if (which == 1) {
                     na::Params np{QKL, PTV + (size_t)768 * MT, a.in[21] + (size_t)l * 8 * 15 * 31, YMIX}; const int nunits = lastl ? 512 : 544;
@@ -1203,13 +1335,19 @@
                 } else {
                     lru::Params lp{QKL, (const bf16_t*)(ws + WS_LW) + (size_t)l * 2 * 4 * 2 * 64 * 64, a.in[22] + (size_t)l * 4 * 256, a.in[23] + (size_t)l * 256, a.in[25] + (size_t)l * 512, a.in[27] + (size_t)l * 512,
                                     a.in[28] + (size_t)l * 512, (f32x2*)(ws + WS_AGG), YMIX};
-                    REP2(2) for (int su = c.bx; su < 264; su += c.G) lru::super_unit<false>(c.lds, lp, su);
+                    REP2(2) { if (c.G == 256) { lru::super_unit<false>(c.lds, lp, c.bx);
+                                  const int hu = c.bx < 8 ? c.bx : (c.bx >= 40 && c.bx < 48 ? c.bx - 32 : -1);
+                                  if (hu >= 0) lru::super_unit<false>(c.lds, lp, 256 + (hu >> 1), 1 + (hu & 1)); }
+                              else for (int su = c.bx; su < 264; su += c.G) lru::super_unit<false>(c.lds, lp, su); }
                 }
             }
             if (!lastl) { __syncthreads(); FRESH();
-                for (int u = c.bx; u < 256; u += c.G) mk::hy_ctx_unit(c, u, PTV, (const float*)(ws + WS_KFC), a.in[12] + (size_t)l * 3 * 768, a.in[13] + (size_t)l * 768, a.in[20] + (size_t)l * 512, YMIX); }
-        }
-        SEAM(pb + 1);
+                const bool hskip = c.G == 256 && (c.bx < 8 || (c.bx >= 40 && c.bx < 48));
+                const int hextra = (c.G == 256 && c.bx >= 48 && c.bx < 64) ? (c.bx < 56 ? c.bx - 48 : c.bx - 16) : -1;
+                for (int u = hskip ? 256 : c.bx; u < 256; u += c.G) mk::hy_ctx_unit(c, u, PTV, (const float*)(ws + WS_KFC), a.in[12] + (size_t)l * 3 * 768, a.in[13] + (size_t)l * 768, a.in[20] + (size_t)l * 512, YMIX);
+                if (hextra >= 0) mk::hy_ctx_unit(c, hextra, PTV, (const float*)(ws + WS_KFC), a.in[12] + (size_t)l * 3 * 768, a.in[13] + (size_t)l * 768, a.in[20] + (size_t)l * 512, YMIX); }
+        }
+        if (!(l != 0 && c.G == 256 && lo == 0 && hi == NPHASE)) SEAM(pb + 1);
         if (IN(pb + 2)) REP(pb + 2) {
             unsigned* Zs = (unsigned*)HSCR + (size_t)c.bx * SEQ; unsigned* Rs = (unsigned*)HSCR + (size_t)(256 + c.bx) * SEQ;
             REP2(3) for (int u = c.bx; u < 256; u += c.G) { const int ch = (c.G == 256) ? (u & 7) * 32 + (u >> 3) : u;
@@ -1220,7 +1358,7 @@
 #pragma unroll 1
             for (int stg = 0; stg < 2; ++stg) { const int which = stg ^ ((c.bx >> 3) & 1);
                 __syncthreads();
-                if (which == 0) { FRESH(); mk::p_hy_transpose(c, (const bf16_t*)(ws + WS_YHT), YMIX); }
+                if (which == 0) { FRESH(); mk::p_hy_transpose(c, (const bf16_t*)(ws + WS_YHT), YMIX, !lastl); }
                 else {
                     lru::Params lp{QKL, (const bf16_t*)(ws + WS_LW) + (size_t)l * 2 * 4 * 2 * 64 * 64, a.in[22] + (size_t)l * 4 * 256, a.in[23] + (size_t)l * 256, a.in[25] + (size_t)l * 512, a.in[27] + (size_t)l * 512,
                                     a.in[28] + (size_t)l * 512, (f32x2*)(ws + WS_AGG), YMIX};
@@ -1232,21 +1370,21 @@
         if (IN(pb + 4)) REP(pb + 4) {
             pg8::Sched S; const int nMt = (lastl ? NLAT : MT) / 256; S.ph.s0 = pg8::GSeg{YMIX, Wout_t + (size_t)l * D * D, Y, nMt, D / 256, D, 0}; S.ph.s1 = S.ph.s0; S.ph.n0 = S.ph.total = nMt * (D / 256); S.ph.K = D; S.ph.pad = 0; S.G = c.G; S.c = c.bx;
             pg8::gemm_phase(c.lds, S, E);
-            if (l == 0 && c.G == 256) { FRESH(); mk::p_weights_late(c, a, 8, WI_LAYER, DEPTH * WI_LAYER); __syncthreads(); mk::p_filt_h2(c, a, 1, DEPTH, 8); }
+            if (l == 0 && c.G == 256) { FRESH(); mk::p_filt_h2(c, a, 1, DEPTH, 8); }
         }
         SEAM(pb + 4);
         if (IN(pb + 5)) { FRESH();
 #ifdef MK_DUP_RP
-            if (l == 1) mk::p_rowpass(c, YMIX, a.in[0], XC, (float*)(ws + WS_PTV), (float*)(ws + WS_PTV) + (size_t)NLAT * D, a.in[7] + (size_t)l * D, modl, 2, a.in[8] + (size_t)l * D, modl, 3, (bf16_t*)(ws + WS_KF), NLAT);
-#endif
-            mk::p_rowpass(c, Y, l == 0 ? a.in[0] : out, l == 0 ? a.in[2] : XC, out, XC, a.in[7] + (size_t)l * D, modl, 2, a.in[8] + (size_t)l * D, modl, 3, H, nrows);
+            if (l == 1) mk::p_rowpass(c, YMIX, a.in[0], XC, (float*)(ws + WS_PTV), (float*)(ws + WS_PTV) + (size_t)NLAT * D, a.in[7] + (size_t)l * D, modl, 2, a.in[8] + (size_t)l * D, modl, 3, (bf16_t*)(ws + WS_KF), NLAT, false, false);
+#endif
+            mk::p_rowpass(c, Y, l == 0 ? a.in[0] : out, l == 0 ? a.in[2] : XC, out, XC, a.in[7] + (size_t)l * D, modl, 2, a.in[8] + (size_t)l * D, modl, 3, H, nrows, l != 0, true);
             if (!lastl && c.G != 256) mk::p_filt_k(c, a, l + 1, false);
         }
         SEAM(pb + 5);
         if (IN(pb + 6)) REP(pb + 6) {
             pg8::Sched S; const int nMt = (lastl ? NLAT : MT) / 256; S.ph.s0 = pg8::GSeg{H, Wgu_t + (size_t)l * 2 * DFF * D, ACT, nMt, 2 * DFF / 256, DFF, 1}; S.ph.s1 = S.ph.s0; S.ph.n0 = S.ph.total = nMt * (2 * DFF / 256); S.ph.K = D; S.ph.pad = 0; S.G = c.G; S.c = c.bx;
             pg8::gemm_phase(c.lds, S, E);
-            if (!lastl && c.G == 256) { FRESH(); mk::p_filt_k(c, a, l + 1, false, 44); }
+            if (!lastl && c.G == 256) { FRESH(); mk::p_weights_late(c, a, 44, (l + 1) * WI_LAYER, (l + 2) * WI_LAYER); __syncthreads(); mk::p_filt_k(c, a, l + 1, false, 44); }
         }
         SEAM(pb + 6);
         if (IN(pb + 7)) REP(pb + 7) {
@@ -1260,7 +1398,11 @@
         }
         SEAM(pb + 7);
         if (IN(pb + 8)) { FRESH();
-            mk::p_rowpass(c, Y, out, XC, out, XC, a.in[9] + (size_t)l * D, modl, 5, lastl ? (const float*)nullptr : a.in[6] + (size_t)(l + 1) * D, lastl ? modl : modl + 3 * 6 * D, 0, YMIX, nrows);
+            mk::Ctx c2 = c; bool dofilt = false;
+            if (!lastl && c.G == 256) { dofilt = c.bx >= 16 && c.bx < 32; c2.bx = c.bx < 16 ? c.bx : c.bx - 16; c2.G = 240; }
+            if (dofilt) { const bf16_t* KF = (const bf16_t*)(ws + WS_KF); const int u = FEARLY + c.bx - 16, order = u >> 8, ch = u & 255;
+                fft::filter_unit(c.lds, KF + (size_t)((order * 2 + 0) * 256 + ch) * SEQ, KF + (size_t)((order * 2 + 1) * 256 + ch) * SEQ, KFS + ((size_t)order * 256 + ch) * 2 * SEQ); }
+            else mk::p_rowpass(c2, Y, out, XC, out, XC, a.in[9] + (size_t)l * D, modl, 5, lastl ? (const float*)nullptr : a.in[6] + (size_t)(l + 1) * D, lastl ? modl : modl + 3 * 6 * D, 0, YMIX, nrows, true, !lastl);
         }
         SEAM(pb + 8);
     }
```

Measured after the change: 2.554 ms. 1.08x faster.
